# Optimization experiments

Measured on AMD Instinct MI355X. Metric: run time of the kernel, lower is better.

The kernel has to match this reference:

```python
import math
import jax, jax.numpy as jnp
from jax import lax
import numpy as np


D_MODEL = 2048
BATCH = 8
SEQ = 2048
DEPTH = 2

GRID_W = 64
CTX_LEN = 256
MIX_WIDTH = D_MODEL
ATT_WIDTH = MIX_WIDTH // 2
ATT_V_DIM = 128
ATT_QK_DIM = 64
ATT_HEADS = ATT_WIDTH // ATT_V_DIM
MLSTM_WIDTH = MIX_WIDTH - ATT_WIDTH
MLSTM_V_DIM = 256
MLSTM_QK_DIM = 128
MLSTM_HEADS = MLSTM_WIDTH // MLSTM_V_DIM
MLSTM_CHUNK = 64
CONV_WIDTH = 3
GATE_SOFTCAP = 15.0
ROPE_BASE = 10000.0
Q_BLOCK = 128
EPS = 1e-6

IN_SPLITS = (
    ATT_HEADS * 2 * ATT_QK_DIM,
    ATT_HEADS * 2 * ATT_QK_DIM,
    ATT_WIDTH,
    ATT_WIDTH,
    MLSTM_HEADS * MLSTM_QK_DIM,
    MLSTM_HEADS * MLSTM_QK_DIM,
    MLSTM_WIDTH,
    MLSTM_WIDTH,
    MLSTM_WIDTH,
    4 * MLSTM_HEADS,
)
IN_COLS = sum(IN_SPLITS)


def rms_norm(x, w):
    xf = x.astype(jnp.float32)
    y = xf * lax.rsqrt(jnp.mean(xf * xf, axis=-1, keepdims=True) + EPS)
    return (y * w.astype(jnp.float32)).astype(x.dtype)


def split_cols(p):
    idx = np.cumsum(IN_SPLITS)[:-1].tolist()
    return jnp.split(p, idx, axis=-1)


def axial_rope_tables(n_tokens):
    rows = n_tokens // GRID_W
    row = jnp.repeat(jnp.arange(rows), GRID_W).astype(jnp.float32)
    col = jnp.tile(jnp.arange(GRID_W), rows).astype(jnp.float32)
    n_freq = ATT_QK_DIM // 4
    inv = ROPE_BASE ** (-jnp.arange(n_freq, dtype=jnp.float32) / n_freq)
    ang = jnp.concatenate([row[:, None] * inv, col[:, None] * inv], axis=-1)
    return jnp.cos(ang), jnp.sin(ang)


def apply_rope(x, cos, sin):
    xf = x.astype(jnp.float32)
    x1, x2 = xf[..., 0::2], xf[..., 1::2]
    c = cos[:, None, None, :]
    s = sin[:, None, None, :]
    out = jnp.stack([x1 * c - x2 * s, x1 * s + x2 * c], axis=-1).reshape(x.shape)
    return out.astype(x.dtype)


def diff_softmax_mix(q, k, v, lam):
    s = jnp.einsum('bqhcd,bkhcd->bhcqk', q, k).astype(jnp.float32) * (ATT_QK_DIM ** -0.5)
    p = jax.nn.softmax(s, axis=-1)
    a = p[:, :, 0] - lam * p[:, :, 1]
    return jnp.einsum('bhqk,bkhe->bqhe', a.astype(v.dtype), v)


def diff_attention_branch(lat, ctx, lam_q1, lam_k1, lam_q2, lam_k2, subln_w, layer_idx, need_ctx_out):
    q, k, v, g = lat
    qc, kc, vc, gc = ctx
    B, T = q.shape[:2]
    f32 = jnp.float32
    lam_init = 0.8 - 0.6 * math.exp(-0.3 * layer_idx)
    lam = (jnp.exp(jnp.sum(lam_q1.astype(f32) * lam_k1.astype(f32)))
           - jnp.exp(jnp.sum(lam_q2.astype(f32) * lam_k2.astype(f32))) + lam_init)
    qk_heads = lambda t: t.reshape(t.shape[0], t.shape[1], ATT_HEADS, 2, ATT_QK_DIM)
    v_heads = lambda t: t.reshape(t.shape[0], t.shape[1], ATT_HEADS, ATT_V_DIM)
    cos, sin = axial_rope_tables(T)
    q = apply_rope(qk_heads(q), cos, sin)
    k = apply_rope(qk_heads(k), cos, sin)
    kc, vc = qk_heads(kc), v_heads(vc)
    k_all = jnp.concatenate([kc, k], axis=1)
    v_all = jnp.concatenate([vc, v_heads(v)], axis=1)
    n_blocks = T // Q_BLOCK
    q_blocks = jnp.swapaxes(q.reshape(B, n_blocks, Q_BLOCK, ATT_HEADS, 2, ATT_QK_DIM), 0, 1)
    o = lax.map(lambda qb: diff_softmax_mix(qb, k_all, v_all, lam), q_blocks)
    o = jnp.swapaxes(o, 0, 1).reshape(B, T, ATT_HEADS, ATT_V_DIM)

    def finish(o, gate):
        o = rms_norm(o, subln_w) * (1.0 - lam_init)
        return o.reshape(o.shape[0], o.shape[1], ATT_WIDTH) * jax.nn.silu(gate)

    y = finish(o, g)
    yc = finish(diff_softmax_mix(qk_heads(qc), kc, vc, lam), gc) if need_ctx_out else None
    return y, yc


def short_conv(x, w, b):
    pad = CONV_WIDTH // 2
    T = x.shape[1]
    xp = jnp.pad(x, ((0, 0), (pad, pad), (0, 0)))
    y = b
    for j in range(CONV_WIDTH):
        y = y + w[j] * xp[:, j:j + T]
    return y


def mlstm_chunkwise(q, k, v, ig, lf, state):
    B, H, T, _ = q.shape
    dv = v.shape[-1]
    nc = T // MLSTM_CHUNK

    def chunks(t):
        return jnp.moveaxis(t.reshape(B, H, nc, MLSTM_CHUNK, *t.shape[3:]), 2, 0)

    tril = jnp.tril(jnp.ones((MLSTM_CHUNK, MLSTM_CHUNK), dtype=bool))

    def step(carry, xs):
        C, n, m = carry
        qc, kc, vc, ic, fc = xs
        b = jnp.cumsum(fc, axis=-1)
        logw = jnp.where(tril, b[..., :, None] - b[..., None, :] + ic[..., None, :], -jnp.inf)
        inter = b + m[..., None]
        m_row = jnp.maximum(inter, jnp.max(logw, axis=-1))
        w = jnp.exp(logw - m_row[..., None])
        s = jnp.einsum('bhld,bhsd->bhls', qc, kc) * w
        sc = jnp.exp(inter - m_row)
        numer = sc[..., None] * jnp.einsum('bhld,bhde->bhle', qc, C) + jnp.einsum('bhls,bhse->bhle', s, vc)
        denom = sc * jnp.einsum('bhld,bhd->bhl', qc, n) + jnp.sum(s, axis=-1)
        h = numer / jnp.maximum(jnp.abs(denom), jnp.exp(-m_row))[..., None]
        b_last = b[..., -1]
        g = b_last[..., None] - b + ic
        m_new = jnp.maximum(b_last + m, jnp.max(g, axis=-1))
        wk = jnp.exp(g - m_new[..., None])
        decay = jnp.exp(b_last + m - m_new)
        C_new = decay[..., None, None] * C + jnp.einsum('bhsd,bhse->bhde', wk[..., None] * kc, vc)
        n_new = decay[..., None] * n + jnp.einsum('bhs,bhsd->bhd', wk, kc)
        return (C_new, n_new, m_new), h

    state, h = lax.scan(step, state, (chunks(q), chunks(k), chunks(v), chunks(ig), chunks(lf)))
    h = jnp.moveaxis(h, 0, 2).reshape(B, H, T, dv)
    return h, state


def mlstm_branch(lat, ctx, conv_w, conv_b, i_bias, f_bias, head_norm_w, need_ctx_out):
    f32 = jnp.float32

    def prep(q, k, v, gates):
        qk = jax.nn.silu(short_conv(jnp.concatenate([q, k], axis=-1), conv_w, conv_b))
        q, k = jnp.split(qk, 2, axis=-1)
        B, T = q.shape[:2]
        heads = lambda t, d: t.reshape(B, T, MLSTM_HEADS, d).transpose(0, 2, 1, 3).astype(f32)
        q = heads(q, MLSTM_QK_DIM)
        k = heads(k, MLSTM_QK_DIM) * (MLSTM_QK_DIM ** -0.5)
        v = heads(v, MLSTM_V_DIM)
        gp = gates.astype(f32).reshape(B, T, 2, 2, MLSTM_HEADS)
        cap = lambda t: GATE_SOFTCAP * jnp.tanh(t / GATE_SOFTCAP)
        ig = cap(gp[:, :, 0] + i_bias.astype(f32))
        lf = jax.nn.log_sigmoid(cap(gp[:, :, 1] + f_bias.astype(f32)))
        return q, k, v, ig.transpose(2, 0, 3, 1), lf.transpose(2, 0, 3, 1)

    ql, kl, vl, igl, lfl = prep(lat[0], lat[1], lat[2], lat[5])
    qc, kc, vc, igc, lfc = prep(ctx[0], ctx[1], ctx[2], ctx[5])
    B = ql.shape[0]
    h_lat, h_ctx = [], []
    for d in range(2):
        flip = (lambda t: jnp.flip(t, axis=2)) if d == 1 else (lambda t: t)
        state0 = (jnp.zeros((B, MLSTM_HEADS, MLSTM_QK_DIM, MLSTM_V_DIM), f32),
                  jnp.zeros((B, MLSTM_HEADS, MLSTM_QK_DIM), f32),
                  jnp.zeros((B, MLSTM_HEADS), f32))
        hc, state = mlstm_chunkwise(flip(qc), flip(kc), flip(vc), flip(igc[d]), flip(lfc[d]), state0)
        hl, _ = mlstm_chunkwise(flip(ql), flip(kl), flip(vl), flip(igl[d]), flip(lfl[d]), state)
        h_lat.append(flip(hl))
        h_ctx.append(flip(hc))

    def finish(h, o, g):
        Bh, H, T, dv = h.shape
        h = rms_norm(h.transpose(0, 2, 1, 3), head_norm_w.reshape(H, dv)).reshape(Bh, T, H * dv)
        return h.astype(o.dtype) * jax.nn.sigmoid(o) * jax.nn.silu(g)

    y = finish(h_lat[0] + h_lat[1], lat[3], lat[4])
    yc = finish(h_ctx[0] + h_ctx[1], ctx[3], ctx[4]) if need_ctx_out else None
    return y, yc


def hybrid_layer(x, xc, mod, mod_c, w_in, w_out, norm_pre, norm_post,
                 lam_q1, lam_k1, lam_q2, lam_k2, attn_subln,
                 conv_w, conv_b, i_bias, f_bias, mlstm_norm, layer_idx, need_ctx_out):
    shift, scale, gate = jnp.split(mod, 3, axis=-1)
    shift_c, scale_c, gate_c = jnp.split(mod_c, 3, axis=-1)
    h = rms_norm(x, norm_pre) * (1.0 + scale[:, None]) + shift[:, None]
    hc = rms_norm(xc, norm_pre) * (1.0 + scale_c) + shift_c
    pl = split_cols(h @ w_in)
    pc = split_cols(hc @ w_in)
    ya, yac = diff_attention_branch(pl[:4], pc[:4], lam_q1, lam_k1, lam_q2, lam_k2,
                                    attn_subln, layer_idx, need_ctx_out)
    ym, ymc = mlstm_branch(pl[4:], pc[4:], conv_w, conv_b, i_bias, f_bias, mlstm_norm, need_ctx_out)
    y = jnp.concatenate([ya, ym], axis=-1) @ w_out
    x = x + gate[:, None] * rms_norm(y, norm_post)
    if need_ctx_out:
        yc = jnp.concatenate([yac, ymc], axis=-1) @ w_out
        xc = xc + gate_c * rms_norm(yc, norm_post)
    return x, xc


def setup_inputs(seed: int = 0) -> dict:
    key = jax.random.key(seed)
    ks = jax.random.split(key, 20)
    f32 = jnp.float32
    nrm = lambda k, shape: jax.random.normal(k, shape, dtype=f32)
    return {
        'x': nrm(ks[0], (BATCH, SEQ, D_MODEL)),
        'c': nrm(ks[1], (BATCH, D_MODEL)),
        'ctx': nrm(ks[2], (BATCH, CTX_LEN, D_MODEL)),
        'c_ctx': nrm(ks[3], (D_MODEL,)),
        'w_ada': nrm(ks[4], (DEPTH, D_MODEL, 3 * D_MODEL)) * (0.5 * D_MODEL ** -0.5),
        'b_ada': nrm(ks[5], (DEPTH, 3 * D_MODEL)) * 0.02,
        'norm_pre': 1.0 + 0.05 * nrm(ks[6], (DEPTH, D_MODEL)),
        'norm_post': 1.0 + 0.05 * nrm(ks[7], (DEPTH, D_MODEL)),
        'w_in': nrm(ks[8], (DEPTH, D_MODEL, IN_COLS)) * (D_MODEL ** -0.5),
        'w_out': nrm(ks[9], (DEPTH, MIX_WIDTH, D_MODEL)) * (MIX_WIDTH ** -0.5),
        'lam_q1': 0.1 * nrm(ks[10], (DEPTH, ATT_QK_DIM)),
        'lam_k1': 0.1 * nrm(ks[11], (DEPTH, ATT_QK_DIM)),
        'lam_q2': 0.1 * nrm(ks[12], (DEPTH, ATT_QK_DIM)),
        'lam_k2': 0.1 * nrm(ks[13], (DEPTH, ATT_QK_DIM)),
        'attn_subln': 1.0 + 0.05 * nrm(ks[14], (DEPTH, ATT_V_DIM)),
        'conv_w': nrm(ks[15], (DEPTH, CONV_WIDTH, 2 * MLSTM_HEADS * MLSTM_QK_DIM)) * (CONV_WIDTH ** -0.5),
        'conv_b': 0.02 * nrm(ks[16], (DEPTH, 2 * MLSTM_HEADS * MLSTM_QK_DIM)),
        'i_bias': 0.1 * nrm(ks[17], (DEPTH, 2, MLSTM_HEADS)),
        'f_bias': jnp.linspace(3.0, 6.0, MLSTM_HEADS, dtype=f32) + 0.1 * nrm(ks[18], (DEPTH, 2, MLSTM_HEADS)),
        'mlstm_norm': 1.0 + 0.05 * nrm(ks[19], (DEPTH, MLSTM_WIDTH)),
    }


def reference(x, c, ctx, c_ctx, w_ada, b_ada, norm_pre, norm_post, w_in, w_out,
              lam_q1, lam_k1, lam_q2, lam_k2, attn_subln, conv_w, conv_b,
              i_bias, f_bias, mlstm_norm):
    xc = ctx
    sc = jax.nn.silu(c)
    sc_ctx = jax.nn.silu(c_ctx)
    for l in range(DEPTH):
        mod = sc @ w_ada[l] + b_ada[l]
        mod_c = sc_ctx @ w_ada[l] + b_ada[l]
        x, xc = hybrid_layer(x, xc, mod, mod_c, w_in[l], w_out[l], norm_pre[l], norm_post[l],
                             lam_q1[l], lam_k1[l], lam_q2[l], lam_k2[l], attn_subln[l],
                             conv_w[l], conv_b[l], i_bias[l], f_bias[l], mlstm_norm[l],
                             l, l < DEPTH - 1)
    return x
```

## Files before the change

### kernel.hip

```cpp
#include <hip/hip_runtime.h>
#include <hip/hip_cooperative_groups.h>
#include <stdint.h>
#include <math.h>

#define DEVI __device__ __forceinline__
constexpr int LDS_PHASE_BYTES = 155648;
typedef unsigned short bf16_t;

constexpr int DM = 2048, NBATCH = 8, SEQ = 2048, CTXL = 256;
constexpr int NLAT = NBATCH * SEQ, NCTX = NBATCH * CTXL, NTOK = NLAT + NCTX;
constexpr int INC = 8208, NP = 8192, MODW = 6144;
constexpr int C_QA = 0, C_KA = 1024, C_VA = 2048, C_GA = 3072, C_QB = 4096, C_KB = 4608, C_VB = 5120, C_OB = 6144, C_GB = 7168;
constexpr float EPS = 1e-6f;

constexpr size_t MiB = (size_t)1 << 20;
constexpr size_t WS_CTL = 0, WS_MOD = 1 * MiB, WS_SC = WS_MOD + 512 * 1024, WS_ROPE = 2 * MiB, WS_GATES = 3 * MiB, WS_WOUT = 8 * MiB,
                 WS_WIN = 24 * MiB, WS_XC = 56 * MiB, WS_H = 72 * MiB, WS_HM = 144 * MiB, WS_P = 216 * MiB, WS_END = 504 * MiB;

DEVI int opaque_tid() {
    const unsigned hw = (unsigned)__builtin_amdgcn_s_getreg((5 << 11) | 4) & 63u;
    const unsigned w = *((const volatile __attribute__((address_space(3))) unsigned char*)(LDS_PHASE_BYTES + 128) + hw);
    int ln; asm volatile("v_mbcnt_lo_u32_b32 %0, -1, 0\n\tv_mbcnt_hi_u32_b32 %0, -1, %0" : "=v"(ln));
    return (int)(__builtin_amdgcn_readfirstlane(w) << 6) | ln;
}
DEVI float bf2f(bf16_t v) { return __uint_as_float(((unsigned)v) << 16); }
DEVI bf16_t f2bf(float f) { unsigned u = __float_as_uint(f); return (bf16_t)((u + 0x7fffu + ((u >> 16) & 1u)) >> 16); }
DEVI unsigned pk2(float lo, float hi) { return (unsigned)f2bf(lo) | ((unsigned)f2bf(hi) << 16); }
DEVI float row16_sum(float v) {
    v += __builtin_bit_cast(float, __builtin_amdgcn_update_dpp(0, __builtin_bit_cast(int, v), 0xB1, 0xF, 0xF, false));
    v += __builtin_bit_cast(float, __builtin_amdgcn_update_dpp(0, __builtin_bit_cast(int, v), 0x4E, 0xF, 0xF, false));
    v += __builtin_bit_cast(float, __builtin_amdgcn_update_dpp(0, __builtin_bit_cast(int, v), 0x141, 0xF, 0xF, false));
    v += __builtin_bit_cast(float, __builtin_amdgcn_update_dpp(0, __builtin_bit_cast(int, v), 0x140, 0xF, 0xF, false));
    return v;
}
DEVI float rl_f(float v, int l) { return __builtin_bit_cast(float, __builtin_amdgcn_readlane(__builtin_bit_cast(int, v), l)); }
DEVI float wave_sum(float v) { v = row16_sum(v); return (rl_f(v, 0) + rl_f(v, 16)) + (rl_f(v, 32) + rl_f(v, 48)); }
DEVI float half_sum(float v, int hi) { v = row16_sum(v); const float a = rl_f(v, 0) + rl_f(v, 16), b = rl_f(v, 32) + rl_f(v, 48); return hi ? b : a; }
DEVI float silu_f(float x) { return x / (1.f + expf(-x)); }
DEVI float sigmoid_f(float x) { return 1.f / (1.f + expf(-x)); }


DEVI void transpose_item(const float* __restrict__ W, int ldw, int K, int N, bf16_t* __restrict__ WT, float* scr, int item, int lane) {
    const int nblk = N / 32, kb = item / nblk, nb = item % nblk, k0 = 64 * kb, n0 = 32 * nb;
    float tv[32];
#pragma unroll
    for (int i = 0; i < 32; ++i) tv[i] = W[(size_t)(k0 + 2 * i + (lane >> 5)) * ldw + n0 + (lane & 31)];
#pragma unroll
    for (int i = 0; i < 32; ++i) scr[(2 * i + (lane >> 5)) * 33 + (lane & 31)] = tv[i];
    asm volatile("s_waitcnt lgkmcnt(0)" ::: "memory");
    const int c = lane & 7;
#pragma unroll
    for (int j = 0; j < 4; ++j) {
        const int n = (lane >> 3) + 8 * j; const float* s = scr + (8 * c) * 33 + n;
        uint4 o; o.x = pk2(s[0 * 33], s[1 * 33]); o.y = pk2(s[2 * 33], s[3 * 33]); o.z = pk2(s[4 * 33], s[5 * 33]); o.w = pk2(s[6 * 33], s[7 * 33]);
        *(uint4*)(WT + (size_t)(n0 + n) * K + k0 + 8 * c) = o;
    }
    asm volatile("s_waitcnt lgkmcnt(0)" ::: "memory");
}

namespace pg8 {
#define PG8_LAS __attribute__((address_space(3)))
typedef unsigned short bf16_t;
typedef short bf16x8 __attribute__((ext_vector_type(8)));
typedef float f32x4 __attribute__((ext_vector_type(4)));
typedef unsigned u32x4 __attribute__((ext_vector_type(4)));
constexpr int BM = 256, BK = 64, HALF = 128, HTB = HALF * BK * 2  , STAGE_BYTES = 8 * HTB, NXCD = 8, WGM = 8;

__host__ __device__ __forceinline__ int lds_byte(int r, int c) { const int st = (r >> 4) * 2 + (c >> 5), rr = r & 15, cc = c & 31, ob = rr * 64 + cc * 2; return st * 1024 + (ob ^ (((ob >> 9) & 1) << 5)); }
__host__ __device__ __forceinline__ void stage_rc(int b, int& R, int& C) { const int st = b / 1024, sb = b % 1024, swz = sb ^ (((sb >> 9) & 1) << 5); R = (st >> 1) * 16 + swz / 64; C = (st & 1) * 32 + (swz % 64) / 2; }
__host__ __device__ __forceinline__ int perm32(int rho) { const int n = rho >> 4, i = rho & 15; return 8 * (i >> 2) + 4 * n + (i & 3); }

struct Unit { int pm, pn; };
struct Gemm { const bf16_t* A; const bf16_t* Bt; int M, N, K; };

struct StaticOrder {
    int nM, nN, nwg, G, c;
    __host__ __device__ void init(int M, int N, int G_, int c_) { nM = M / BM; nN = N / BM; nwg = nM * nN; G = G_; c = c_; }
    __host__ __device__ bool next(int i, Unit& u) const {
        const long L = (long)i * G + c; if (L >= nwg) return false;
        int wgid = (int)L; { const int q = nwg / NXCD, r = nwg % NXCD, xcd = wgid % NXCD, off = wgid / NXCD; wgid = (xcd < r ? xcd * (q + 1) : r * (q + 1) + (xcd - r) * q) + off; }
        const int nig = WGM * nN, gid = wgid / nig, fm = gid * WGM, gsz = (nM - fm) < WGM ? (nM - fm) : WGM;
        u.pm = fm + ((wgid % nig) % gsz); u.pn = (wgid % nig) / gsz; return true;
    }
    __device__ __forceinline__ void a_ready(const Unit&) const {}
    __device__ __forceinline__ void done(const Unit&) const {}
};

__device__ __forceinline__ unsigned cvt_pk_bf16(float lo, float hi) { unsigned r; asm volatile("v_cvt_pk_bf16_f32 %0, %1, %2" : "=v"(r) : "v"(lo), "v"(hi)); return r; }

struct EpiBf16 {
    static constexpr bool PERM = true, AFTER_DRAIN = false;
    bf16_t* O; int ldc;
    __device__ __forceinline__ void operator()(const f32x4 (&acc)[2][2][4][2], const Unit& u, int wr, int wc, int fr, int fq) const {
        const int row0 = u.pm * BM + wr * 64 + fr, col0 = u.pn * BM + wc * 32 + 8 * fq;
#pragma unroll
        for (int ai = 0; ai < 2; ++ai)
#pragma unroll
            for (int m = 0; m < 4; ++m) { bf16_t* rowp = O + (size_t)(row0 + ai * HALF + m * 16) * ldc + col0;
#pragma unroll
                for (int bj = 0; bj < 2; ++bj) { const f32x4 v0 = acc[ai][bj][m][0], v1 = acc[ai][bj][m][1];
                    u32x4 w; w.x = cvt_pk_bf16(v0[0], v0[1]); w.y = cvt_pk_bf16(v0[2], v0[3]); w.z = cvt_pk_bf16(v1[0], v1[1]); w.w = cvt_pk_bf16(v1[2], v1[3]);
                    *(u32x4*)(rowp + bj * HALF) = w; } }
    }
};
struct EpiInProj {
    static constexpr bool PERM = true, AFTER_DRAIN = false;
    bf16_t* O; int ldc; const float* rope;
    __device__ __forceinline__ void operator()(const f32x4 (&acc)[2][2][4][2], const Unit& u, int wr, int wc, int fr, int fq) const {
        const int row0 = u.pm * BM + wr * 64 + fr, col0 = u.pn * BM + wc * 32 + 8 * fq;
        const bool do_rope = (u.pn < 8) && (u.pm < 64);
        const float qsc = (u.pn < 4) ? 0.18033688011112042f : 1.f;
#pragma unroll
        for (int ai = 0; ai < 2; ++ai)
#pragma unroll
            for (int m = 0; m < 4; ++m) { const int row = row0 + ai * HALF + m * 16; bf16_t* rowp = O + (size_t)row * ldc + col0;
                f32x4 cs01 = {1.f, 0.f, 1.f, 0.f}, cs23 = {1.f, 0.f, 1.f, 0.f};
                if (do_rope) { const int pos = (wc & 1) ? (row & 63) : ((row >> 6) & 31); const f32x4* rp = (const f32x4*)(rope + (size_t)(pos * 16 + 4 * fq) * 2); cs01 = rp[0]; cs23 = rp[1]; }
#pragma unroll
                for (int bj = 0; bj < 2; ++bj) { f32x4 v0 = acc[ai][bj][m][0], v1 = acc[ai][bj][m][1];
                    if (do_rope) {
                        const float a0 = v0[0] * cs01[0] - v0[1] * cs01[1], a1 = v0[0] * cs01[1] + v0[1] * cs01[0];
                        const float a2 = v0[2] * cs01[2] - v0[3] * cs01[3], a3 = v0[2] * cs01[3] + v0[3] * cs01[2];
                        const float b0 = v1[0] * cs23[0] - v1[1] * cs23[1], b1 = v1[0] * cs23[1] + v1[1] * cs23[0];
                        const float b2 = v1[2] * cs23[2] - v1[3] * cs23[3], b3 = v1[2] * cs23[3] + v1[3] * cs23[2];
                        v0 = (f32x4){a0, a1, a2, a3}; v1 = (f32x4){b0, b1, b2, b3};
                    }
                    v0 = v0 * qsc; v1 = v1 * qsc;
                    u32x4 w; w.x = cvt_pk_bf16(v0[0], v0[1]); w.y = cvt_pk_bf16(v0[2], v0[3]); w.z = cvt_pk_bf16(v1[0], v1[1]); w.w = cvt_pk_bf16(v1[2], v1[3]);
                    *(u32x4*)(rowp + bj * HALF) = w; } }
    }
};

template <class Epi, class Sched, bool ALIGN_EPI = false, bool SP2 = false>
__device__ __forceinline__ void gemm_phase(PG8_LAS unsigned char* lds, const Gemm g, const Sched& S, const Epi& E) {
    const int tid = opaque_tid(), wid = __builtin_amdgcn_readfirstlane(tid >> 6), lane = tid & 63, wr = wid >> 2, wc = wid & 3, fr = lane & 15, fq = lane >> 4;
    const int K = g.K, nt = K / BK;
    unsigned voffA[2], voffB[2];
#pragma unroll
    for (int i = 0; i < 2; ++i) { int R, C; stage_rc(tid * 16 + i * 8192, R, C); const int Rb = Epi::PERM ? ((R & ~31) + perm32(R & 31)) : R;
        voffA[i] = (unsigned)(R * K + C) * 2u; voffB[i] = (unsigned)(Rb * K + C) * 2u; }
    const size_t kstep = (size_t)(BK * 2);
    const size_t hstep = (size_t)HALF * K * 2;
    const size_t tstep = 2 * hstep;
    const unsigned ldsw = (unsigned)wid * 1024u;
    const int aoff = lds_byte(wr * 64 + fr, fq * 8), boff = lds_byte(wc * 32 + fr, fq * 8);
#define PG8_SA(b, h) (((b) * 2 + (h)) * HTB)
#define PG8_SB(b, h) ((4 + (b) * 2 + (h)) * HTB)
#define PG8_STAGE(bufoff, gbase, voff) do { _Pragma("unroll") for (int _i = 0; _i < 2; ++_i) \
        __builtin_amdgcn_global_load_lds((const unsigned*)((const char*)(gbase) + (voff)[_i]), (PG8_LAS unsigned*)(lds + (bufoff) + ldsw + _i * 8192), 16, 0, 0); } while (0)
#define PG8_LDA(dst, b, h) do { _Pragma("unroll") for (int m = 0; m < 4; ++m) _Pragma("unroll") for (int k = 0; k < 2; ++k) dst[m][k] = *(const PG8_LAS bf16x8*)(lds + PG8_SA(b, h) + aoff + m * 2048 + k * 1024); } while (0)
#define PG8_LDB(dst, b, h) do { _Pragma("unroll") for (int n = 0; n < 2; ++n) _Pragma("unroll") for (int k = 0; k < 2; ++k) dst[n][k] = *(const PG8_LAS bf16x8*)(lds + PG8_SB(b, h) + boff + n * 2048 + k * 1024); } while (0)
#define PG8_MMA(ai, bj, At, Bt) do { __builtin_amdgcn_s_setprio(1); _Pragma("unroll") for (int m = 0; m < 4; ++m) _Pragma("unroll") for (int n = 0; n < 2; ++n) _Pragma("unroll") for (int k = 0; k < 2; ++k) \
        acc[ai][bj][m][n] = __builtin_amdgcn_mfma_f32_16x16x32_bf16(Bt[n][k], At[m][k], acc[ai][bj][m][n], 0, 0, 0); __builtin_amdgcn_s_setprio(0); } while (0)
#define PG8_WAIT_V(n) asm volatile("s_waitcnt vmcnt(" #n ")" ::: "memory")
#define PG8_WAIT_L(n) asm volatile("s_waitcnt lgkmcnt(" #n ")" ::: "memory")
#define PG8_BAR __builtin_amdgcn_s_barrier()
#define PG8_SCHED __builtin_amdgcn_sched_barrier(0)
    Unit cur, nxt; int ui = 0;
    if (!S.next(0, cur)) return;
    f32x4 acc[2][2][4][2];
#pragma unroll
    for (int a = 0; a < 2; ++a)
#pragma unroll
        for (int b = 0; b < 2; ++b)
#pragma unroll
            for (int m = 0; m < 4; ++m)
#pragma unroll
                for (int n = 0; n < 2; ++n) acc[a][b][m][n] = (f32x4){0.f, 0.f, 0.f, 0.f};
    bf16x8 At[4][2], B0[2][2], B1[2][2];
    const char* cA = (const char*)g.A + (size_t)cur.pm * tstep; const char* cB = (const char*)g.Bt + (size_t)cur.pn * tstep;
    S.a_ready(cur);
    if constexpr (SP2) {
        PG8_STAGE(PG8_SB(0, 0), cB, voffB); PG8_STAGE(PG8_SB(0, 1), cB + hstep, voffB); PG8_STAGE(PG8_SA(0, 0), cA, voffA); PG8_STAGE(PG8_SA(0, 1), cA + hstep, voffA);
        if (wr == 1) PG8_BAR;
        PG8_WAIT_V(2); PG8_BAR;
        PG8_STAGE(PG8_SB(1, 0), cB + kstep, voffB); PG8_STAGE(PG8_SA(1, 0), cA + kstep, voffA); PG8_STAGE(PG8_SB(1, 1), cB + hstep + kstep, voffB);
        PG8_WAIT_V(6); PG8_BAR;
    } else {
        PG8_STAGE(PG8_SB(0, 0), cB, voffB); PG8_STAGE(PG8_SA(0, 0), cA, voffA); PG8_STAGE(PG8_SB(0, 1), cB + hstep, voffB); PG8_STAGE(PG8_SA(0, 1), cA + hstep, voffA);
        if (wr == 1) PG8_BAR;
        PG8_WAIT_V(4); PG8_BAR;
        PG8_STAGE(PG8_SB(1, 0), cB + kstep, voffB); PG8_STAGE(PG8_SA(1, 0), cA + kstep, voffA); PG8_STAGE(PG8_SB(1, 1), cB + hstep + kstep, voffB);
        PG8_WAIT_V(6); PG8_BAR;
    }
    for (;;) {
        const bool has_next = S.next(ui + 1, nxt);
        const char* nA = has_next ? (const char*)g.A + (size_t)nxt.pm * tstep : cA; const char* nB = has_next ? (const char*)g.Bt + (size_t)nxt.pn * tstep : cB;
        for (int t = 0; t < nt; t += 2) {
            const bool last = (t == nt - 2);
            const char* a1 = cA + (size_t)(t + 1) * kstep;
            const char* a2 = last ? nA : cA + (size_t)(t + 2) * kstep; const char* b2 = last ? nB : cB + (size_t)(t + 2) * kstep;
            const char* a3 = a2 + kstep; const char* b3 = b2 + kstep;
            if (last && has_next) S.a_ready(nxt);
            if constexpr (SP2) {
            PG8_LDB(B0, 0, 0); PG8_LDB(B1, 0, 1); PG8_SCHED; PG8_LDA(At, 0, 0); PG8_STAGE(PG8_SA(1, 1), a1 + hstep, voffA);
            PG8_WAIT_V(8); PG8_WAIT_L(0); PG8_BAR; PG8_MMA(0, 0, At, B0); PG8_MMA(0, 1, At, B1); PG8_BAR; PG8_SCHED;
            PG8_LDA(At, 0, 1); PG8_STAGE(PG8_SB(0, 0), b2, voffB); PG8_STAGE(PG8_SB(0, 1), b2 + hstep, voffB); PG8_STAGE(PG8_SA(0, 0), a2, voffA);
            PG8_WAIT_V(8); PG8_WAIT_L(0); PG8_BAR; PG8_MMA(1, 0, At, B0); PG8_MMA(1, 1, At, B1); PG8_BAR; PG8_SCHED;
            PG8_LDB(B0, 1, 0); PG8_LDB(B1, 1, 1); PG8_SCHED; PG8_LDA(At, 1, 0); PG8_STAGE(PG8_SA(0, 1), a2 + hstep, voffA);
            PG8_WAIT_V(8); PG8_WAIT_L(0); PG8_BAR; PG8_MMA(0, 0, At, B0); PG8_MMA(0, 1, At, B1); PG8_BAR; PG8_SCHED;
            PG8_LDA(At, 1, 1); PG8_STAGE(PG8_SB(1, 0), b3, voffB); PG8_STAGE(PG8_SB(1, 1), b3 + hstep, voffB); PG8_STAGE(PG8_SA(1, 0), a3, voffA);
            PG8_WAIT_V(8); PG8_WAIT_L(0); PG8_BAR; PG8_MMA(1, 0, At, B0); PG8_MMA(1, 1, At, B1); PG8_BAR; PG8_SCHED;
            } else {
            PG8_LDB(B0, 0, 0); PG8_SCHED; PG8_LDA(At, 0, 0); PG8_STAGE(PG8_SA(1, 1), a1 + hstep, voffA);
            PG8_WAIT_L(8); PG8_BAR; PG8_WAIT_L(0); PG8_MMA(0, 0, At, B0); PG8_BAR; PG8_SCHED;
            PG8_LDB(B1, 0, 1); PG8_STAGE(PG8_SB(0, 0), b2, voffB);
            PG8_BAR; PG8_WAIT_L(0); PG8_MMA(0, 1, At, B1); PG8_BAR;
            PG8_LDA(At, 0, 1); PG8_STAGE(PG8_SA(0, 0), a2, voffA);
            PG8_BAR; PG8_WAIT_L(0); PG8_MMA(1, 0, At, B0); PG8_BAR; PG8_SCHED;
            PG8_STAGE(PG8_SB(0, 1), b2 + hstep, voffB);
            PG8_WAIT_V(6); PG8_BAR; PG8_MMA(1, 1, At, B1); PG8_BAR;
            PG8_LDB(B0, 1, 0); PG8_SCHED; PG8_LDA(At, 1, 0); PG8_STAGE(PG8_SA(0, 1), a2 + hstep, voffA);
            PG8_WAIT_L(8); PG8_BAR; PG8_WAIT_L(0); PG8_MMA(0, 0, At, B0); PG8_BAR; PG8_SCHED;
            PG8_LDB(B1, 1, 1); PG8_STAGE(PG8_SB(1, 0), b3, voffB);
            PG8_BAR; PG8_WAIT_L(0); PG8_MMA(0, 1, At, B1); PG8_BAR;
            PG8_LDA(At, 1, 1); PG8_STAGE(PG8_SA(1, 0), a3, voffA);
            PG8_BAR; PG8_WAIT_L(0); PG8_MMA(1, 0, At, B0); PG8_BAR; PG8_SCHED;
            PG8_STAGE(PG8_SB(1, 1), b3 + hstep, voffB);
            PG8_WAIT_V(6); PG8_BAR; PG8_MMA(1, 1, At, B1); PG8_BAR;
            }
        }
        if constexpr (ALIGN_EPI) { if (wr == 0) PG8_BAR; }
        if constexpr (!Epi::AFTER_DRAIN) { E(acc, cur, wr, wc, fr, fq); S.done(cur); }
        if (!has_next) break;
#pragma unroll
        for (int a = 0; a < 2; ++a)
#pragma unroll
            for (int b = 0; b < 2; ++b)
#pragma unroll
                for (int m = 0; m < 4; ++m)
#pragma unroll
                    for (int n = 0; n < 2; ++n) acc[a][b][m][n] = (f32x4){0.f, 0.f, 0.f, 0.f};
        cur = nxt; cA = nA; cB = nB; ++ui;
        if constexpr (ALIGN_EPI) { if (wr == 1) PG8_BAR; }
    }
    PG8_WAIT_V(0);
    if constexpr (!ALIGN_EPI) { if (wr == 0) PG8_BAR; }
    PG8_BAR;
    if constexpr (Epi::AFTER_DRAIN) { E.fused(acc, cur, wr, wc, fr, fq, lds, wid, lane); S.done(cur); }
#undef PG8_SA
#undef PG8_SB
#undef PG8_STAGE
#undef PG8_LDA
#undef PG8_LDB
#undef PG8_MMA
#undef PG8_WAIT_V
#undef PG8_WAIT_L
#undef PG8_BAR
#undef PG8_SCHED
}
}

namespace att {
using bf16x8 = __attribute__((ext_vector_type(8))) short;
using s16x4  = __attribute__((ext_vector_type(4))) short;
using f32x16 = __attribute__((ext_vector_type(16))) float;
using u32x4  = __attribute__((ext_vector_type(4))) unsigned;
constexpr int NW = 8, QBLK = 32, KVBLK = 64, QROWS = 128;
constexpr float SCALE = 0.125f, QPRESCALE = SCALE * 1.4426950408889634f, THRL = 8.f;
constexpr int SHM_V = KVBLK * 128 * 2, SHM_K = KVBLK * 128 * 2, SHM_ATTN = 2 * SHM_V + 2 * SHM_K + NW * 64 * 4;
#define KSWZ(row, colB) ((row) * 256 + ((colB) ^ (((row) & 7) << 4)))
#define SBAR() __builtin_amdgcn_sched_barrier(0)
__device__ __forceinline__ int crow(int r, int hi) { return (r & 3) + 8 * (r >> 2) + 4 * hi; }
__device__ __forceinline__ unsigned cvtpk(float lo, float hi) { unsigned r; asm volatile("v_cvt_pk_bf16_f32 %0, %1, %2" : "=v"(r) : "v"(lo), "v"(hi)); return r; }
__device__ __forceinline__ void partialSM(f32x16& p0, f32x16& p1, float& mhat, f32x16& negm, float& alpha) {
  float a = fmaxf(fmaxf(p0[0], p0[1]), p1[0]), b2 = fmaxf(fmaxf(p0[2], p0[3]), p1[1]); a = fmaxf(fmaxf(a, p1[2]), p1[3]);
#pragma unroll
  for (int r = 4; r < 16; r += 4) { a = fmaxf(fmaxf(a, p0[r]), p0[r + 1]); b2 = fmaxf(fmaxf(b2, p0[r + 2]), p0[r + 3]); a = fmaxf(fmaxf(a, p1[r]), p1[r + 1]); b2 = fmaxf(fmaxf(b2, p1[r + 2]), p1[r + 3]); }
  float rm = fmaxf(a, b2);
  { auto rr = __builtin_amdgcn_permlane32_swap(__float_as_uint(rm), __float_as_uint(rm), false, false);
    rm = fmaxf(__uint_as_float(rr[0]), __uint_as_float(rr[1])); }
  alpha = 1.f;
  if (__builtin_expect(__any(rm > THRL), 0)) {
    const float dl = fmaxf(rm, 0.f); mhat += dl;
#pragma unroll
    for (int r = 0; r < 16; ++r) { p0[r] -= dl; p1[r] -= dl; }
#pragma unroll
    for (int r = 0; r < 16; ++r) negm[r] = -mhat;
    alpha = __builtin_amdgcn_exp2f(-dl);
  }
#pragma unroll
  for (int r = 0; r < 16; ++r) p0[r] = __builtin_amdgcn_exp2f(p0[r]);
}
__device__ __forceinline__ void finishSM(f32x16& p0, f32x16& p1, float alpha, float& l_reg, bf16x8& pa0, bf16x8& pa1, bf16x8& pa2, bf16x8& pa3) {
#pragma unroll
  for (int r = 0; r < 16; ++r) p1[r] = __builtin_amdgcn_exp2f(p1[r]);
  float ps = 0;
#pragma unroll
  for (int r = 0; r < 16; ++r) ps += p0[r];
#pragma unroll
  for (int r = 0; r < 16; ++r) ps += p1[r];
  { auto rr = __builtin_amdgcn_permlane32_swap(__float_as_uint(ps), __float_as_uint(ps), false, false);
    ps = __uint_as_float(rr[0]) + __uint_as_float(rr[1]); }
  l_reg = l_reg * alpha + ps;
#define PK4(P, BASE, OUT) do { unsigned a0 = cvtpk(P[BASE + 0], P[BASE + 1]), a1 = cvtpk(P[BASE + 2], P[BASE + 3]);   \
    unsigned b0 = cvtpk(P[BASE + 4], P[BASE + 5]), b1 = cvtpk(P[BASE + 6], P[BASE + 7]);                              \
    auto r0 = __builtin_amdgcn_permlane32_swap(a0, b0, false, false); auto r1 = __builtin_amdgcn_permlane32_swap(a1, b1, false, false); \
    u32x4 w = {r0[0], r1[0], r0[1], r1[1]}; OUT = *reinterpret_cast<bf16x8*>(&w); } while (0)
  PK4(p0, 0, pa0); PK4(p0, 8, pa1); PK4(p1, 0, pa2); PK4(p1, 8, pa3);
#undef PK4
}
__device__ __forceinline__ void qkt(f32x16& p0, f32x16& p1, const char* Ks, const bf16x8* qr, const f32x16& negm, int r32, int hi, int sub) {
#pragma unroll
  for (int d0 = 0; d0 < 4; ++d0) { const int cb = (sub * 64 + d0 * 16 + hi * 8) * 2;
    const bf16x8 b0 = *reinterpret_cast<const bf16x8*>(Ks + KSWZ(r32, cb));
    const bf16x8 b1 = *reinterpret_cast<const bf16x8*>(Ks + KSWZ(32 + r32, cb));
    if (d0 == 0) { p0 = __builtin_amdgcn_mfma_f32_32x32x16_bf16(b0, qr[0], negm, 0, 0, 0); p1 = __builtin_amdgcn_mfma_f32_32x32x16_bf16(b1, qr[0], negm, 0, 0, 0); }
    else { p0 = __builtin_amdgcn_mfma_f32_32x32x16_bf16(b0, qr[d0], p0, 0, 0, 0); p1 = __builtin_amdgcn_mfma_f32_32x32x16_bf16(b1, qr[d0], p1, 0, 0, 0); } }
}
__device__ __forceinline__ void qkt_lds(f32x16& p0, f32x16& p1, const char* Ks, const char* qrow  , float mh, int r32, int hi, int sub) {
#pragma unroll
  for (int r = 0; r < 16; ++r) { p0[r] = -mh; p1[r] = -mh; }
#pragma unroll
  for (int d0 = 0; d0 < 4; ++d0) { const int cb = (sub * 64 + d0 * 16 + hi * 8) * 2;
    const bf16x8 qf = *reinterpret_cast<const bf16x8*>(qrow + d0 * 32);
    const bf16x8 b0 = *reinterpret_cast<const bf16x8*>(Ks + KSWZ(r32, cb));
    const bf16x8 b1 = *reinterpret_cast<const bf16x8*>(Ks + KSWZ(32 + r32, cb));
    p0 = __builtin_amdgcn_mfma_f32_32x32x16_bf16(b0, qf, p0, 0, 0, 0);
    p1 = __builtin_amdgcn_mfma_f32_32x32x16_bf16(b1, qf, p1, 0, 0, 0); }
}
__device__ __forceinline__ void partialSM2(f32x16& p0, f32x16& p1, float& mhat, float& alpha) {
  float a = fmaxf(fmaxf(p0[0], p0[1]), p1[0]), b2 = fmaxf(fmaxf(p0[2], p0[3]), p1[1]); a = fmaxf(fmaxf(a, p1[2]), p1[3]);
#pragma unroll
  for (int r = 4; r < 16; r += 4) { a = fmaxf(fmaxf(a, p0[r]), p0[r + 1]); b2 = fmaxf(fmaxf(b2, p0[r + 2]), p0[r + 3]); a = fmaxf(fmaxf(a, p1[r]), p1[r + 1]); b2 = fmaxf(fmaxf(b2, p1[r + 2]), p1[r + 3]); }
  float rm = fmaxf(a, b2);
  { auto rr = __builtin_amdgcn_permlane32_swap(__float_as_uint(rm), __float_as_uint(rm), false, false);
    rm = fmaxf(__uint_as_float(rr[0]), __uint_as_float(rr[1])); }
  alpha = 1.f;
  if (__builtin_expect(__any(rm > THRL), 0)) {
    const float dl = fmaxf(rm, 0.f); mhat += dl;
#pragma unroll
    for (int r = 0; r < 16; ++r) { p0[r] -= dl; p1[r] -= dl; }
    alpha = __builtin_amdgcn_exp2f(-dl);
  }
#pragma unroll
  for (int r = 0; r < 16; ++r) p0[r] = __builtin_amdgcn_exp2f(p0[r]);
}
#define ATT_PK4(P, BASE, OUT) do { unsigned a0_ = cvtpk(P[BASE + 0], P[BASE + 1]), a1_ = cvtpk(P[BASE + 2], P[BASE + 3]);   \
    unsigned b0_ = cvtpk(P[BASE + 4], P[BASE + 5]), b1_ = cvtpk(P[BASE + 6], P[BASE + 7]);                              \
    auto r0_ = __builtin_amdgcn_permlane32_swap(a0_, b0_, false, false); auto r1_ = __builtin_amdgcn_permlane32_swap(a1_, b1_, false, false); \
    u32x4 w_ = {r0_[0], r1_[0], r0_[1], r1_[1]}; OUT = *reinterpret_cast<bf16x8*>(&w_); } while (0)
__device__ __forceinline__ void partialSM3(f32x16& p0, f32x16& p1, float& mhat, float& alpha, bf16x8& pa0, bf16x8& pa1, float& ps0) {
  float a = fmaxf(fmaxf(p0[0], p0[1]), p1[0]), b2 = fmaxf(fmaxf(p0[2], p0[3]), p1[1]); a = fmaxf(fmaxf(a, p1[2]), p1[3]);
#pragma unroll
  for (int r = 4; r < 16; r += 4) { a = fmaxf(fmaxf(a, p0[r]), p0[r + 1]); b2 = fmaxf(fmaxf(b2, p0[r + 2]), p0[r + 3]); a = fmaxf(fmaxf(a, p1[r]), p1[r + 1]); b2 = fmaxf(fmaxf(b2, p1[r + 2]), p1[r + 3]); }
  float rm = fmaxf(a, b2);
  { auto rr = __builtin_amdgcn_permlane32_swap(__float_as_uint(rm), __float_as_uint(rm), false, false);
    rm = fmaxf(__uint_as_float(rr[0]), __uint_as_float(rr[1])); }
  alpha = 1.f;
  if (__builtin_expect(__any(rm > THRL), 0)) {
    const float dl = fmaxf(rm, 0.f); mhat += dl;
#pragma unroll
    for (int r = 0; r < 16; ++r) { p0[r] -= dl; p1[r] -= dl; }
    alpha = __builtin_amdgcn_exp2f(-dl);
  }
  float s_ = 0.f;
#pragma unroll
  for (int r = 0; r < 16; ++r) { p0[r] = __builtin_amdgcn_exp2f(p0[r]); s_ += p0[r]; }
  ps0 = s_;
  ATT_PK4(p0, 0, pa0); ATT_PK4(p0, 8, pa1);
}
__device__ __forceinline__ void finishSM3(f32x16& p1, float alpha, float ps0, float& l_reg, bf16x8& pa2, bf16x8& pa3) {
#pragma unroll
  for (int r = 0; r < 16; ++r) p1[r] = __builtin_amdgcn_exp2f(p1[r]);
  float ps = ps0;
#pragma unroll
  for (int r = 0; r < 16; ++r) ps += p1[r];
  { auto rr = __builtin_amdgcn_permlane32_swap(__float_as_uint(ps), __float_as_uint(ps), false, false);
    ps = __uint_as_float(rr[0]) + __uint_as_float(rr[1]); }
  l_reg = l_reg * alpha + ps;
  ATT_PK4(p1, 0, pa2); ATT_PK4(p1, 8, pa3);
}
__device__ __forceinline__ int v_st(int k, int c) { const int kk = (k & ~0xC) | ((k & 4) << 1) | ((k & 8) >> 1); return ((kk >> 3) * 4 + (c >> 5)) * 512 + ((kk & 7) * 32 + (c & 31)) * 2; }
__device__ __forceinline__ int v_rd_base(int lane) { return ((lane & 3) << 3) | (((lane >> 2) & 3) << 6) | (((lane >> 4) & 1) << 5) | (((lane >> 5) & 1) << 8); }
constexpr int v_rd_off(int d0, int ks, int half) { return d0 * 512 + ks * 4096 + half * 2048; }
template <int OFF> __device__ __forceinline__ s16x4 tr_read(int vb) {
  s16x4 r; asm volatile("ds_read_b64_tr_b16 %0, %1 offset:%2" : "=&v"(r) : "v"(vb), "i"(OFF) : "memory"); return r;
}
template <int D0> __device__ __forceinline__ void pv_one(f32x16& od, int vb, bf16x8 pa0, bf16x8 pa1, bf16x8 pa2, bf16x8 pa3) {
  const s16x4 l0 = tr_read<v_rd_off(D0, 0, 0)>(vb), h0 = tr_read<v_rd_off(D0, 0, 1)>(vb), l1 = tr_read<v_rd_off(D0, 1, 0)>(vb), h1 = tr_read<v_rd_off(D0, 1, 1)>(vb);
  const s16x4 l2 = tr_read<v_rd_off(D0, 2, 0)>(vb), h2 = tr_read<v_rd_off(D0, 2, 1)>(vb), l3 = tr_read<v_rd_off(D0, 3, 0)>(vb), h3 = tr_read<v_rd_off(D0, 3, 1)>(vb);
  asm volatile("s_waitcnt lgkmcnt(0)" ::: "memory"); SBAR();
#define PK(L, H) (bf16x8){L[0], L[1], L[2], L[3], H[0], H[1], H[2], H[3]}
  od = __builtin_amdgcn_mfma_f32_32x32x16_bf16(pa0, PK(l0, h0), od, 0, 0, 0);
  od = __builtin_amdgcn_mfma_f32_32x32x16_bf16(pa1, PK(l1, h1), od, 0, 0, 0);
  od = __builtin_amdgcn_mfma_f32_32x32x16_bf16(pa2, PK(l2, h2), od, 0, 0, 0);
  od = __builtin_amdgcn_mfma_f32_32x32x16_bf16(pa3, PK(l3, h3), od, 0, 0, 0);
#undef PK
}
__device__ __forceinline__ void pv_d0(f32x16* o, int vb, bf16x8 pa0, bf16x8 pa1, bf16x8 pa2, bf16x8 pa3) {
  pv_one<0>(o[0], vb, pa0, pa1, pa2, pa3); pv_one<1>(o[1], vb, pa0, pa1, pa2, pa3); pv_one<2>(o[2], vb, pa0, pa1, pa2, pa3); pv_one<3>(o[3], vb, pa0, pa1, pa2, pa3);
}
__device__ __forceinline__ long ktile_row(int b, int t) { return t < 4 ? (long)(NLAT + b * CTXL + 64 * t) : (long)(b * SEQ + 64 * (t - 4)); }

constexpr int QROWS2 = 256, QT_ROWB = 272, QT_OFF = 2 * SHM_V + 2 * SHM_K + NW * 64 * 4, SHM_ATTN2 = QT_OFF + NW * 32 * QT_ROWB;
static_assert(SHM_ATTN2 <= LDS_PHASE_BYTES, "attention LDS map");
__device__ __forceinline__ void attn_unit2(const bf16_t* __restrict__ Pm, bf16_t* __restrict__ Y, long qrow0, int b, int hh, int NT, float lam, float lam_init,
                                           const float* __restrict__ subln, char* lds) {
  const int tid = opaque_tid(), wid = __builtin_amdgcn_readfirstlane(tid >> 6), lane = tid & 63, r32 = lane & 31, hi = lane >> 5;
  char* V_lds = lds; char* K_lds = lds + 2 * SHM_V;
  float* ws = (float*)(lds + 2 * SHM_V + 2 * SHM_K) + wid * 64; float* li_l = ws; float* al_l = ws + 32;
  char* qt = lds + QT_OFF + wid * (32 * QT_ROWB);
  const long wrow0 = qrow0 + wid * QBLK;
#pragma unroll
  for (int c8 = 0; c8 < 8; ++c8) { const int row = c8 * 4 + (lane >> 4), ch = lane & 15;
    *(uint4*)(qt + row * QT_ROWB + ch * 16) = *(const uint4*)(Pm + (wrow0 + row) * NP + C_QA + hh * 128 + ch * 8); }
  float mh0 = 0.f, mh1 = 0.f, l0 = 0.f, l1 = 0.f; f32x16 o0[4] = {}, o1[4] = {};
  const int vb0 = (int)(uintptr_t)V_lds + v_rd_base(lane);
  const unsigned ldsb = (unsigned)(uintptr_t)lds + (unsigned)(wid * 2048);
#define SDMA(t, bb) do { const char* tb_ = (const char*)(Pm + ktile_row(b, (t)) * NP + hh * 128); int ln_ = lane; asm volatile("" : "+v"(ln_)); \
    _Pragma("unroll") for (int i2 = 0; i2 < 2; ++i2) { const int sl = (wid * 2 + i2) * 64 + ln_; \
      const int krow = sl >> 4, kch = (sl & 15) ^ (krow & 7); const int kof = (krow * NP + C_KA + kch * 8) * 2; \
      const int kk = (sl >> 7) * 8 + ((sl & 31) >> 2), vc = ((sl >> 5) & 3) * 32 + (sl & 3) * 8, vk = (kk & ~0xC) | ((kk & 4) << 1) | ((kk & 8) >> 1); const int vof = (vk * NP + C_VA + vc) * 2; \
    __builtin_amdgcn_global_load_lds((const unsigned*)(tb_ + vof), (__attribute__((address_space(3))) unsigned*)(ldsb + (unsigned)((bb) * SHM_V + i2 * 1024)), 16, 0, 0); \
    __builtin_amdgcn_global_load_lds((const unsigned*)(tb_ + kof), (__attribute__((address_space(3))) unsigned*)(ldsb + (unsigned)(2 * SHM_V + (bb) * SHM_K + i2 * 1024)), 16, 0, 0); } } while (0)
#define RESC(o, a) do { if (__any((a) < 1.f)) { if (hi == 0) al_l[r32] = (a); asm volatile("s_waitcnt lgkmcnt(0)" ::: "memory"); \
    _Pragma("unroll") for (int r = 0; r < 16; ++r) { const float f_ = al_l[crow(r, hi)]; _Pragma("unroll") for (int d = 0; d < 4; ++d) o[d][r] *= f_; asm volatile("" ::: "memory"); } } } while (0)
  f32x16 pA1, pB1; float alA, alB, psA, psB; bf16x8 aA0, aA1, aB0, aB1, pa2, pa3;
  const char* qA = qt + r32 * QT_ROWB + (hi * 8) * 2; const char* qB = qA + 128;
  SDMA(0, 0); asm volatile("s_waitcnt vmcnt(0)" ::: "memory"); __syncthreads();
  { f32x16 t0; SBAR(); qkt_lds(t0, pA1, K_lds, qA, mh0, r32, hi, 0); partialSM3(t0, pA1, mh0, alA, aA0, aA1, psA); SBAR(); }
  if (1 < NT) SDMA(1, 1);
  { f32x16 t0; SBAR(); qkt_lds(t0, pB1, K_lds, qB, mh1, r32, hi, 1); finishSM3(pA1, alA, psA, l0, pa2, pa3); SBAR();
    pv_d0(o0, vb0, aA0, aA1, pa2, pa3); partialSM3(t0, pB1, mh1, alB, aB0, aB1, psB); SBAR(); }
  asm volatile("s_waitcnt vmcnt(0)" ::: "memory"); __syncthreads();
  for (int t = 1; t < NT; ++t) {
    const int cur = t & 1, prev = cur ^ 1;
    { f32x16 t0; SBAR(); qkt_lds(t0, pA1, K_lds + cur * SHM_K, qA, mh0, r32, hi, 0); RESC(o1, alB); finishSM3(pB1, alB, psB, l1, pa2, pa3); SBAR();
      pv_d0(o1, vb0 + prev * SHM_V, aB0, aB1, pa2, pa3); partialSM3(t0, pA1, mh0, alA, aA0, aA1, psA); SBAR(); }
    __syncthreads();
    if (t + 1 < NT) SDMA(t + 1, prev);
    RESC(o0, alA);
    { f32x16 t0; SBAR(); qkt_lds(t0, pB1, K_lds + cur * SHM_K, qB, mh1, r32, hi, 1); finishSM3(pA1, alA, psA, l0, pa2, pa3); SBAR();
      pv_d0(o0, vb0 + cur * SHM_V, aA0, aA1, pa2, pa3); partialSM3(t0, pB1, mh1, alB, aB0, aB1, psB); SBAR(); }
    asm volatile("s_waitcnt vmcnt(0)" ::: "memory"); __syncthreads();
  }
  RESC(o1, alB); finishSM3(pB1, alB, psB, l1, pa2, pa3); SBAR();
  pv_d0(o1, vb0 + ((NT - 1) & 1) * SHM_V, aB0, aB1, pa2, pa3);
  if (hi == 0) { li_l[r32] = l0; al_l[r32] = l1; } asm volatile("s_waitcnt lgkmcnt(0)" ::: "memory");
#pragma unroll
  for (int c8 = 0; c8 < 8; ++c8) { const int row = c8 * 4 + (lane >> 4), ch = lane & 15;
    *(uint4*)(qt + row * QT_ROWB + ch * 16) = *(const uint4*)(Pm + (wrow0 + row) * NP + C_GA + hh * 128 + ch * 8); }
  float ss[16];
#pragma unroll
  for (int r = 0; r < 16; ++r) { const float ra = __builtin_amdgcn_rcpf(li_l[crow(r, hi)]), rb = lam * __builtin_amdgcn_rcpf(al_l[crow(r, hi)]); float a = 0.f;
#pragma unroll
    for (int d0 = 0; d0 < 4; ++d0) { o0[d0][r] = o0[d0][r] * ra - o1[d0][r] * rb; a += o0[d0][r] * o0[d0][r]; }
    ss[r] = a; }
#pragma unroll
  for (int r = 0; r < 16; ++r) {
    ss[r] = rsqrtf(half_sum(ss[r], hi) * (1.f / 128.f) + EPS) * (1.f - lam_init);
  }
  float sw[4];
#pragma unroll
  for (int d0 = 0; d0 < 4; ++d0) sw[d0] = subln[d0 * 32 + r32];
  asm volatile("s_waitcnt vmcnt(0) lgkmcnt(0)" ::: "memory");
#pragma unroll
  for (int r = 0; r < 16; ++r) { bf16_t* tp = (bf16_t*)(qt + crow(r, hi) * QT_ROWB) + r32;
#pragma unroll
    for (int d0 = 0; d0 < 4; ++d0) { const float g = bf2f(tp[d0 * 32]); tp[d0 * 32] = f2bf(o0[d0][r] * ss[r] * sw[d0] * (g / (1.f + __expf(-g)))); } }
  asm volatile("s_waitcnt lgkmcnt(0)" ::: "memory");
#pragma unroll
  for (int c8 = 0; c8 < 8; ++c8) { const int row = c8 * 4 + (lane >> 4), ch = lane & 15;
    *(uint4*)(Y + (wrow0 + row) * DM + hh * 128 + ch * 8) = *(const uint4*)(qt + row * QT_ROWB + ch * 16); }
  asm volatile("s_waitcnt lgkmcnt(0)" ::: "memory");
#undef SDMA
#undef RESC
}
__device__ __forceinline__ void attn_phase(const bf16_t* __restrict__ Pm, bf16_t* __restrict__ Y, const float* lq1, const float* lk1, const float* lq2, const float* lk2,
                                           const float* __restrict__ subln, float lam_init, bool ctx_out, unsigned* qcnt  ,
                                           volatile __attribute__((address_space(3))) unsigned* bcast, char* lds) {
  const int tid = opaque_tid(), lane = tid & 63;
  const float lam = rl_f(expf(wave_sum(lq1[lane] * lk1[lane])) - expf(wave_sum(lq2[lane] * lk2[lane])) + lam_init, 0);
  const int G = gridDim.x, bx = blockIdx.x; const int vcu = (G % 8 == 0) ? (bx % 8) * (G / 8) + bx / 8 : bx;
  const int g0 = (G == 256) ? (vcu >> 5) : (bx & 7);
  const int nun = 64 + (ctx_out ? 8 : 0);
  for (int gi = 0; gi < 8; ++gi) {
    const int g = (g0 + gi) & 7;
    for (;;) {
      if (tid == 0) bcast[0] = __hip_atomic_fetch_add(qcnt + 64 * g, 1u, __ATOMIC_RELAXED, __HIP_MEMORY_SCOPE_AGENT);
      __syncthreads();
      const int u = (int)bcast[0];
      __syncthreads();
      if (u >= nun) break;
      if (u < 64) { const int bh = g * 8 + (u >> 3), qb = u & 7, b = bh >> 3, hh = bh & 7; attn_unit2(Pm, Y, (long)b * SEQ + qb * QROWS2, b, hh, 36, lam, lam_init, subln, lds); }
      else { const int bh = g * 8 + (u - 64), b = bh >> 3, hh = bh & 7; attn_unit2(Pm, Y, (long)NLAT + b * CTXL, b, hh, 4, lam, lam_init, subln, lds); }
    }
  }
}
#undef KSWZ
#undef SBAR
}

namespace mls {
using bf16x8 = __attribute__((ext_vector_type(8))) short;
using s16x4  = __attribute__((ext_vector_type(4))) short;
using f32x4  = __attribute__((ext_vector_type(4))) float;
constexpr int QSTRB = 272, SSTRB = 144;
constexpr int VSTRB = 528;
constexpr int L_Q = 0, L_K = L_Q + 64 * QSTRB, L_V = L_K + 64 * QSTRB, L_S = L_V + 64 * VSTRB, L_CT = L_S + 64 * SSTRB, L_SM = L_CT + 256 * QSTRB, L_END = L_SM + 8192;
static_assert(L_END <= LDS_PHASE_BYTES && (L_K % 16) == 0 && (L_V % 16) == 0 && (L_S % 16) == 0 && (L_CT % 16) == 0 && (L_SM % 16) == 0, "mlstm LDS map");
__device__ __forceinline__ f32x4 mfma16(bf16x8 a, bf16x8 b, f32x4 c) { return __builtin_amdgcn_mfma_f32_16x16x32_bf16(a, b, c, 0, 0, 0); }
struct TrPair { s16x4 lo, hi; };
__device__ __forceinline__ TrPair tr_issue(unsigned addr, int rsb) {
  TrPair t;
  asm volatile("ds_read_b64_tr_b16 %0, %1" : "=&v"(t.lo) : "v"(addr) : "memory");
  asm volatile("ds_read_b64_tr_b16 %0, %1" : "=&v"(t.hi) : "v"(addr + 4u * (unsigned)rsb) : "memory");
  return t;
}
__device__ __forceinline__ bf16x8 tr_pack(const TrPair& t) { return (bf16x8){t.lo[0], t.lo[1], t.lo[2], t.lo[3], t.hi[0], t.hi[1], t.hi[2], t.hi[3]}; }
#define TR_PIN(t) asm volatile("" : "+v"((t).lo), "+v"((t).hi))
__device__ __forceinline__ float wave_scan_incl(float v) {
  v += __builtin_bit_cast(float, __builtin_amdgcn_update_dpp(0, __builtin_bit_cast(int, v), 0x111, 0xF, 0xF, false));
  v += __builtin_bit_cast(float, __builtin_amdgcn_update_dpp(0, __builtin_bit_cast(int, v), 0x112, 0xF, 0xF, false));
  v += __builtin_bit_cast(float, __builtin_amdgcn_update_dpp(0, __builtin_bit_cast(int, v), 0x114, 0xF, 0xF, false));
  v += __builtin_bit_cast(float, __builtin_amdgcn_update_dpp(0, __builtin_bit_cast(int, v), 0x118, 0xF, 0xF, false));
  v += __builtin_bit_cast(float, __builtin_amdgcn_update_dpp(0, __builtin_bit_cast(int, v), 0x142, 0xA, 0xF, false));
  v += __builtin_bit_cast(float, __builtin_amdgcn_update_dpp(0, __builtin_bit_cast(int, v), 0x143, 0xC, 0xF, false));
  return v;
}
__device__ __forceinline__ float fast_tanh(float x) { return 1.f - 2.f * __builtin_amdgcn_rcpf(1.f + __expf(2.f * x)); }

__device__ __forceinline__ void tr_v4(unsigned base, TrPair& a0, TrPair& a1, TrPair& b0, TrPair& b1, TrPair& c0, TrPair& c1, TrPair& d0, TrPair& d1) {
  asm volatile(
    "ds_read_b64_tr_b16 %0, %16\n\tds_read_b64_tr_b16 %1, %16 offset:2112\n\tds_read_b64_tr_b16 %2, %16 offset:16896\n\tds_read_b64_tr_b16 %3, %16 offset:19008\n\t"
    "ds_read_b64_tr_b16 %4, %16 offset:32\n\tds_read_b64_tr_b16 %5, %16 offset:2144\n\tds_read_b64_tr_b16 %6, %16 offset:16928\n\tds_read_b64_tr_b16 %7, %16 offset:19040\n\t"
    "ds_read_b64_tr_b16 %8, %16 offset:64\n\tds_read_b64_tr_b16 %9, %16 offset:2176\n\tds_read_b64_tr_b16 %10, %16 offset:16960\n\tds_read_b64_tr_b16 %11, %16 offset:19072\n\t"
    "ds_read_b64_tr_b16 %12, %16 offset:96\n\tds_read_b64_tr_b16 %13, %16 offset:2208\n\tds_read_b64_tr_b16 %14, %16 offset:16992\n\tds_read_b64_tr_b16 %15, %16 offset:19104\n\t"
    "s_waitcnt lgkmcnt(0)"
    : "=&v"(a0.lo), "=&v"(a0.hi), "=&v"(a1.lo), "=&v"(a1.hi), "=&v"(b0.lo), "=&v"(b0.hi), "=&v"(b1.lo), "=&v"(b1.hi),
      "=&v"(c0.lo), "=&v"(c0.hi), "=&v"(c1.lo), "=&v"(c1.hi), "=&v"(d0.lo), "=&v"(d0.hi), "=&v"(d1.lo), "=&v"(d1.hi)
    : "v"(base) : "memory");
}
__device__ __forceinline__ bf16x8 scale_frag(const TrPair& t, const float4 wa, const float4 wb) {
  const float f0 = bf2f((bf16_t)t.lo[0]) * wa.x, f1 = bf2f((bf16_t)t.lo[1]) * wa.y, f2 = bf2f((bf16_t)t.lo[2]) * wa.z, f3 = bf2f((bf16_t)t.lo[3]) * wa.w;
  const float f4 = bf2f((bf16_t)t.hi[0]) * wb.x, f5 = bf2f((bf16_t)t.hi[1]) * wb.y, f6 = bf2f((bf16_t)t.hi[2]) * wb.z, f7 = bf2f((bf16_t)t.hi[3]) * wb.w;
  return __builtin_bit_cast(bf16x8, make_uint4(pk2(f0, f1), pk2(f2, f3), pk2(f4, f5), pk2(f6, f7)));
}

__device__ __forceinline__ void mlstm_unit(const bf16_t* __restrict__ Pm, const bf16_t* __restrict__ QKC  , const float* __restrict__ GATES,
                                           bf16_t* __restrict__ HM, const float* __restrict__ i_bias, const float* __restrict__ f_bias,
                                           int b, int head, int dir, bool ctx_out, char* lds) {
  const int tid = opaque_tid(), wid = __builtin_amdgcn_readfirstlane(tid >> 6), lane = tid & 63, lr = lane & 15, kg = lane >> 4;
  char* q_lds = lds + L_Q; char* k_lds = lds + L_K; char* v_lds = lds + L_V; char* s_lds = lds + L_S; char* ct_lds = lds + L_CT;
  float* bl = (float*)(lds + L_SM); float* bsp = bl + 64; float* av = bsp + 64; float* wkl = av + 64; float* qn = wkl + 64; float* nvec = qn + 64; float* rs = nvec + 128; float* npart = rs + 1024;
  const unsigned lds0 = (unsigned)(uintptr_t)lds;
  const unsigned trq = (unsigned)((8 * kg + (lr >> 2)) * QSTRB + (4 * (lr & 3)) * 2), trv = (unsigned)((8 * kg + (lr >> 2)) * VSTRB + (4 * (lr & 3)) * 2);
  if (tid < 128) nvec[tid] = 0.f;
  const float ibias = i_bias[dir * 4 + head], fbias = f_bias[dir * 4 + head];
  const int chg = tid & 31, rg = tid >> 5; const bool isk = chg >= 16;
  const int qkcol = 1024 + (isk ? 512 : 0) + head * 128 + (chg & 15) * 8;
  const int vrow = tid >> 3, vch = tid & 7;
  uint4 pq0, pq1, pq2, pq3, pv0, pv1, pv2, pv3; float pgi, pgf;
#define MLS_LOAD(c_) do { const int c__ = (c_); const bool ic_ = c__ < 4; const int T_ = ic_ ? CTXL : SEQ, cc_ = ic_ ? c__ : c__ - 4; \
    const long rb_ = ic_ ? (long)(NLAT + b * CTXL) : (long)b * SEQ; const int t0_ = dir ? (T_ - 64 * (cc_ + 1)) : 64 * cc_; \
    { const bf16_t* qp_ = QKC + (rb_ + t0_ + rg) * DM + qkcol; pq0 = *(const uint4*)qp_; pq1 = *(const uint4*)(qp_ + 16 * DM); pq2 = *(const uint4*)(qp_ + 32 * DM); pq3 = *(const uint4*)(qp_ + 48 * DM); } \
    { const uint4* vp_ = (const uint4*)(Pm + (rb_ + t0_ + vrow) * NP + C_VB + head * 256 + vch * 32); pv0 = vp_[0]; pv1 = vp_[1]; pv2 = vp_[2]; pv3 = vp_[3]; } \
    const float* gr_ = GATES + (rb_ + t0_ + (dir ? 63 - lane : lane)) * 16; pgi = gr_[dir * 4 + head]; pgf = gr_[8 + dir * 4 + head]; } while (0)
  MLS_LOAD(0);
  f32x4 Cacc[16];
#pragma unroll
  for (int e = 0; e < 16; ++e) Cacc[e] = (f32x4){0.f, 0.f, 0.f, 0.f};
  float gprev = 0.f;
  __syncthreads();
  for (int c = 0; c < 36; ++c) {
    const bool isctx = c < 4; const int T = isctx ? CTXL : SEQ, cc = isctx ? c : c - 4;
    const long rowbase = isctx ? (long)(NLAT + b * CTXL) : (long)b * SEQ;
    const int t0 = dir ? (T - 64 * (cc + 1)) : 64 * cc;
    const bool need_h = ctx_out || !isctx;
    float gamma, wk_l;
    {
      const float igv = 15.f * fast_tanh((pgi + ibias) * (1.f / 15.f));
      const float fc = 15.f * fast_tanh((pgf + fbias) * (1.f / 15.f));
      const float lfv = fminf(fc, 0.f) - __logf(1.f + __expf(-fabsf(fc)));
      const float bcum = wave_scan_incl(lfv);
      const float b63 = __builtin_bit_cast(float, __builtin_amdgcn_readlane(__builtin_bit_cast(int, bcum), 63));
      gamma = __expf(b63); wk_l = __expf(b63 - bcum + igv);
      if (wid == 0) { bl[lane] = bcum; bsp[lane] = bcum - igv; av[lane] = __expf(bcum); wkl[lane] = wk_l; }
      if (c > 0 && tid < 128) nvec[tid] = gprev * nvec[tid] + (npart[tid] + npart[128 + tid]) + (npart[256 + tid] + npart[384 + tid]);
    }
#pragma unroll
    for (int eblk = 0; eblk < 16; ++eblk) { uint2 w_; w_.x = pk2(Cacc[eblk][0], Cacc[eblk][1]); w_.y = pk2(Cacc[eblk][2], Cacc[eblk][3]);
      *(uint2*)(ct_lds + (eblk * 16 + lr) * QSTRB + (wid * 16 + 4 * kg) * 2) = w_; }
    { char* dst = (isk ? k_lds : q_lds) + (chg & 15) * 16;
      *(uint4*)(dst + (dir ? 63 - rg : rg) * QSTRB) = pq0; *(uint4*)(dst + (dir ? 47 - rg : rg + 16) * QSTRB) = pq1;
      *(uint4*)(dst + (dir ? 31 - rg : rg + 32) * QSTRB) = pq2; *(uint4*)(dst + (dir ? 15 - rg : rg + 48) * QSTRB) = pq3; }
    { char* dst = v_lds + (dir ? 63 - vrow : vrow) * VSTRB + vch * 64;
      *(uint4*)dst = pv0; *(uint4*)(dst + 16) = pv1; *(uint4*)(dst + 32) = pv2; *(uint4*)(dst + 48) = pv3; }
    if (c + 1 < 36) MLS_LOAD(c + 1);
    __syncthreads();
    if (need_h) {
      const int lblk = wid >> 1;
#pragma unroll
      for (int u2 = 0; u2 < 2; ++u2) {
        const int sblk = 2 * (wid & 1) + u2;
        if (sblk <= lblk) {
          f32x4 acc = {0.f, 0.f, 0.f, 0.f};
#pragma unroll
          for (int ks = 0; ks < 4; ++ks) {
            const bf16x8 ka = *(const bf16x8*)(k_lds + (sblk * 16 + lr) * QSTRB + (ks * 32 + 8 * kg) * 2);
            const bf16x8 qb = *(const bf16x8*)(q_lds + (lblk * 16 + lr) * QSTRB + (ks * 32 + 8 * kg) * 2);
            acc = mfma16(ka, qb, acc);
          }
          const int l = lblk * 16 + lr; const float blv = bl[l];
          float v4[4]; float sum = 0.f;
#pragma unroll
          for (int r = 0; r < 4; ++r) { const int sidx = sblk * 16 + 4 * kg + r; const float w = (sidx <= l) ? __expf(blv - bsp[sidx]) : 0.f; v4[r] = acc[r] * w; sum += v4[r]; }
          uint2 w; w.x = pk2(v4[0], v4[1]); w.y = pk2(v4[2], v4[3]);
          *(uint2*)(s_lds + l * SSTRB + (sblk * 16 + 4 * kg) * 2) = w;
          rs[(sblk * 4 + kg) * 64 + l] = sum;
        } else if ((lblk == 0 && sblk == 1) || (lblk == 2 && sblk == 3)) {
          uint2 z_; z_.x = 0u; z_.y = 0u; asm volatile("" : "+v"(z_.x), "+v"(z_.y));
          *(uint2*)(s_lds + (lblk * 16 + lr) * SSTRB + (sblk * 16 + 4 * kg) * 2) = z_;
        }
      }
      { const int l = tid >> 3, part = tid & 7; float a = 0.f;
        const unsigned* qp = (const unsigned*)(q_lds + l * QSTRB + part * 32);
#pragma unroll
        for (int i = 0; i < 8; ++i) { const unsigned wd = qp[i]; a += __uint_as_float(wd << 16) * nvec[part * 16 + 2 * i] + __uint_as_float(wd & 0xffff0000u) * nvec[part * 16 + 2 * i + 1]; }
        a += __builtin_bit_cast(float, __builtin_amdgcn_update_dpp(0, __builtin_bit_cast(int, a), 0xB1, 0xF, 0xF, false));
        a += __builtin_bit_cast(float, __builtin_amdgcn_update_dpp(0, __builtin_bit_cast(int, a), 0x4E, 0xF, 0xF, false));
        a += __builtin_bit_cast(float, __builtin_amdgcn_update_dpp(0, __builtin_bit_cast(int, a), 0x141, 0xF, 0xF, false));
        if (part == 0) qn[l] = a; }
    }
    __syncthreads();
    if (need_h) {
      const int lblk = wid >> 1, l = lblk * 16 + lr, eh = wid & 1;
      float d = av[l] * qn[l];
      for (int sb = 0; sb <= lblk; ++sb) d += (rs[(sb * 4 + 0) * 64 + l] + rs[(sb * 4 + 1) * 64 + l]) + (rs[(sb * 4 + 2) * 64 + l] + rs[(sb * 4 + 3) * 64 + l]);
      const float a_l = av[l], dinv = 1.f / fmaxf(fabsf(d), 1.f);
      bf16x8 qb[4];
#pragma unroll
      for (int ks = 0; ks < 4; ++ks) qb[ks] = *(const bf16x8*)(q_lds + l * QSTRB + (ks * 32 + 8 * kg) * 2);
      const bf16x8 sb0 = *(const bf16x8*)(s_lds + l * SSTRB + (8 * kg) * 2);
      bf16x8 sb1 = sb0; if (lblk >= 2) sb1 = *(const bf16x8*)(s_lds + l * SSTRB + (32 + 8 * kg) * 2);
      const int t = dir ? (t0 + 63 - l) : (t0 + l);
      bf16_t* hp = HM + ((size_t)dir * NTOK + rowbase + t) * 1024 + head * 256 + eh * 128 + 4 * kg;
#pragma unroll
      for (int half = 0; half < 2; ++half) {
        TrPair a0, a1, b0, b1, c0, c1, d0, d1;
        tr_v4(lds0 + L_V + trv + (unsigned)((eh * 8 + half * 4) * 32), a0, a1, b0, b1, c0, c1, d0, d1);
        __builtin_amdgcn_sched_barrier(0);
#define MLS_HTILE(ti, VA0, VA1) do { const int eblk = eh * 8 + half * 4 + (ti); f32x4 acc1 = {0.f, 0.f, 0.f, 0.f}, acc2 = {0.f, 0.f, 0.f, 0.f}; \
          _Pragma("unroll") for (int ks = 0; ks < 4; ++ks) { const bf16x8 ca = *(const bf16x8*)(ct_lds + (eblk * 16 + lr) * QSTRB + (ks * 32 + 8 * kg) * 2); acc1 = mfma16(ca, qb[ks], acc1); } \
          acc2 = mfma16(tr_pack(VA0), sb0, acc2); if (lblk >= 2) acc2 = mfma16(tr_pack(VA1), sb1, acc2); \
          uint2 w_; w_.x = pk2((a_l * acc1[0] + acc2[0]) * dinv, (a_l * acc1[1] + acc2[1]) * dinv); w_.y = pk2((a_l * acc1[2] + acc2[2]) * dinv, (a_l * acc1[3] + acc2[3]) * dinv); \
          *(uint2*)(hp + (half * 4 + (ti)) * 16) = w_; } while (0)
        MLS_HTILE(0, a0, a1); MLS_HTILE(1, b0, b1); MLS_HTILE(2, c0, c1); MLS_HTILE(3, d0, d1);
#undef MLS_HTILE
      }
    }
    {
      bf16x8 kA0, kA1;
      { TrPair ka0, ka1; const unsigned ak = lds0 + L_K + trq + (unsigned)(wid * 32);
        asm volatile("ds_read_b64_tr_b16 %0, %4\n\tds_read_b64_tr_b16 %1, %4 offset:1088\n\tds_read_b64_tr_b16 %2, %4 offset:8704\n\tds_read_b64_tr_b16 %3, %4 offset:9792\n\ts_waitcnt lgkmcnt(0)"
                     : "=&v"(ka0.lo), "=&v"(ka0.hi), "=&v"(ka1.lo), "=&v"(ka1.hi) : "v"(ak) : "memory");
        const float4 w0 = *(const float4*)(wkl + 8 * kg), w1 = *(const float4*)(wkl + 8 * kg + 4), w2 = *(const float4*)(wkl + 32 + 8 * kg), w3 = *(const float4*)(wkl + 36 + 8 * kg);
        kA0 = scale_frag(ka0, w0, w1); kA1 = scale_frag(ka1, w2, w3); }
#pragma unroll
      for (int q4 = 0; q4 < 4; ++q4) {
        TrPair a0, a1, b0, b1, c0, c1, d0, d1;
        tr_v4(lds0 + L_V + trv + (unsigned)(q4 * 128), a0, a1, b0, b1, c0, c1, d0, d1);
        __builtin_amdgcn_sched_barrier(0);
#define MLS_CUPD(ti, V0, V1) do { f32x4 cc_ = Cacc[q4 * 4 + (ti)] * gamma; cc_ = mfma16(kA0, tr_pack(V0), cc_); cc_ = mfma16(kA1, tr_pack(V1), cc_); Cacc[q4 * 4 + (ti)] = cc_; } while (0)
        MLS_CUPD(0, a0, a1); MLS_CUPD(1, b0, b1); MLS_CUPD(2, c0, c1); MLS_CUPD(3, d0, d1);
#undef MLS_CUPD
      }
      { const int dd = tid & 127, sq = tid >> 7; float a = 0.f; const bf16_t* kp = (const bf16_t*)k_lds + (sq * 16) * (QSTRB / 2) + dd;
#pragma unroll
        for (int si = 0; si < 16; ++si) a += bf2f(kp[si * (QSTRB / 2)]) * wkl[sq * 16 + si];
        npart[sq * 128 + dd] = a; }
      gprev = gamma;
    }
    __syncthreads();
  }
#undef MLS_LOAD
}
__device__ __forceinline__ void qkconv_phase(const bf16_t* __restrict__ Pm, bf16_t* __restrict__ QKC, const float* __restrict__ conv_w, const float* __restrict__ conv_b) {
  const int tid = opaque_tid(), lane = tid & 63, wave = tid >> 6;
  const int gw = blockIdx.x * 8 + wave, ngw = gridDim.x * 8;
  const int half = gw & 1, c0 = half * 512 + lane * 8;
  float cw0[8], cw1[8], cw2[8], cbv[8];
#pragma unroll
  for (int i = 0; i < 8; ++i) { cw0[i] = conv_w[c0 + i]; cw1[i] = conv_w[1024 + c0 + i]; cw2[i] = conv_w[2048 + c0 + i]; cbv[i] = conv_b[c0 + i]; }
  const float osc = half ? 0.08838834764831845f : 1.f;
  for (int it = gw >> 1; it < NTOK / 8; it += ngw >> 1) {
    const int r0 = it * 8; const bool isl = r0 < NLAT; const int seq0 = isl ? (r0 / SEQ) * SEQ : NLAT + ((r0 - NLAT) / CTXL) * CTXL, T = isl ? SEQ : CTXL;
    uint4 x[10];
#pragma unroll
    for (int r = 0; r < 10; ++r) { const int t = r0 - seq0 - 1 + r; x[r] = (t >= 0 && t < T) ? *(const uint4*)(Pm + (size_t)(seq0 + t) * NP + C_QB + c0) : make_uint4(0u, 0u, 0u, 0u); }
#pragma unroll
    for (int r = 0; r < 8; ++r) {
      const unsigned a0[4] = {x[r].x, x[r].y, x[r].z, x[r].w}, a1[4] = {x[r + 1].x, x[r + 1].y, x[r + 1].z, x[r + 1].w}, a2[4] = {x[r + 2].x, x[r + 2].y, x[r + 2].z, x[r + 2].w};
      float o[8];
#pragma unroll
      for (int i = 0; i < 8; ++i) {
        const float v0 = (i & 1) ? __uint_as_float(a0[i >> 1] & 0xffff0000u) : __uint_as_float(a0[i >> 1] << 16);
        const float v1 = (i & 1) ? __uint_as_float(a1[i >> 1] & 0xffff0000u) : __uint_as_float(a1[i >> 1] << 16);
        const float v2 = (i & 1) ? __uint_as_float(a2[i >> 1] & 0xffff0000u) : __uint_as_float(a2[i >> 1] << 16);
        const float z = cbv[i] + cw0[i] * v0 + cw1[i] * v1 + cw2[i] * v2;
        o[i] = osc * z / (1.f + __expf(-z));
      }
      uint4 w; w.x = pk2(o[0], o[1]); w.y = pk2(o[2], o[3]); w.z = pk2(o[4], o[5]); w.w = pk2(o[6], o[7]);
      *(uint4*)(QKC + (size_t)(r0 + r) * DM + 1024 + c0) = w;
    }
  }
}
__device__ __forceinline__ void mlstm_phase(const bf16_t* __restrict__ Pm, const bf16_t* __restrict__ QKC, const float* __restrict__ GATES, bf16_t* __restrict__ HM,
                                            const float* __restrict__ i_bias, const float* __restrict__ f_bias, bool ctx_out, char* lds) {
  const int G = gridDim.x, bx = blockIdx.x;
  if (G == 256) { const int vcu = (bx % 8) * 32 + bx / 8; if ((vcu & 31) < 8) { const int u = (vcu >> 5) * 8 + (vcu & 31); mlstm_unit(Pm, QKC, GATES, HM, i_bias, f_bias, u >> 3, (u >> 1) & 3, u & 1, ctx_out, lds); } }
  else for (int u = bx; u < 64; u += G) mlstm_unit(Pm, QKC, GATES, HM, i_bias, f_bias, u >> 3, (u >> 1) & 3, u & 1, ctx_out, lds);
}
}

DEVI void mod_unit(int unit, const float* __restrict__ c, const float* __restrict__ c_ctx, const float* __restrict__ w_ada, const float* __restrict__ b_ada, float* __restrict__ MOD, float* ldsf) {
    const int tid = opaque_tid(), ci = tid & 63, kgp = tid >> 6;
    const int l = unit / 96, cb = unit % 96;
    float* sc = ldsf; float* red = ldsf + 9 * DM;
    for (int i = tid; i < 9 * DM; i += 512) { const float v = (i < 8 * DM) ? c[i] : c_ctx[i - 8 * DM]; sc[i] = silu_f(v); }
    __syncthreads();
    float acc[9];
#pragma unroll
    for (int r = 0; r < 9; ++r) acc[r] = 0.f;
    const float* w = w_ada + (size_t)l * DM * MODW + cb * 64 + ci;
#pragma unroll 32
    for (int k = kgp * 256; k < kgp * 256 + 256; ++k) {
        const float wv = w[(size_t)k * MODW];
#pragma unroll
        for (int r = 0; r < 9; ++r) acc[r] += sc[r * DM + k] * wv;
    }
#pragma unroll
    for (int r = 0; r < 9; ++r) red[(kgp * 9 + r) * 64 + ci] = acc[r];
    __syncthreads();
    for (int idx = tid; idx < 9 * 64; idx += 512) {
        const int r = idx >> 6, cc = idx & 63; float s = 0.f;
#pragma unroll
        for (int g = 0; g < 8; ++g) s += red[(g * 9 + r) * 64 + cc];
        MOD[(size_t)(l * 9 + r) * MODW + cb * 64 + cc] = s + b_ada[l * MODW + cb * 64 + cc];
    }
    __syncthreads();
}
DEVI void transpose_items(const float* __restrict__ W, int ldw, int K, int N, bf16_t* __restrict__ WT, float* scr, int gw, int ngw, int lane) {
    const int nitems = (K / 64) * (N / 32);
    for (int it = gw; it < nitems; it += ngw) transpose_item(W, ldw, K, N, WT, scr, it, lane);
}
DEVI void finish_row(const bf16_t* __restrict__ P, const bf16_t* __restrict__ HM, const float* __restrict__ mnorm, bf16_t* __restrict__ Y, int row, int lane) {
#pragma unroll
    for (int head = 0; head < 4; ++head) {
        const int col = head * 256 + 4 * lane;
        const uint2 a = *(const uint2*)(HM + (size_t)row * 1024 + col), c = *(const uint2*)(HM + ((size_t)NTOK + row) * 1024 + col);
        float h[4];
        h[0] = __uint_as_float(a.x << 16) + __uint_as_float(c.x << 16); h[1] = __uint_as_float(a.x & 0xffff0000u) + __uint_as_float(c.x & 0xffff0000u);
        h[2] = __uint_as_float(a.y << 16) + __uint_as_float(c.y << 16); h[3] = __uint_as_float(a.y & 0xffff0000u) + __uint_as_float(c.y & 0xffff0000u);
        const float ss = wave_sum(h[0] * h[0] + h[1] * h[1] + h[2] * h[2] + h[3] * h[3]);
        const float r = rsqrtf(ss * (1.f / 256.f) + EPS);
        const uint2 ov = *(const uint2*)(P + (size_t)row * NP + C_OB + col), gv = *(const uint2*)(P + (size_t)row * NP + C_GB + col);
        const float o[4] = {__uint_as_float(ov.x << 16), __uint_as_float(ov.x & 0xffff0000u), __uint_as_float(ov.y << 16), __uint_as_float(ov.y & 0xffff0000u)};
        const float g[4] = {__uint_as_float(gv.x << 16), __uint_as_float(gv.x & 0xffff0000u), __uint_as_float(gv.y << 16), __uint_as_float(gv.y & 0xffff0000u)};
        const float4 w = *(const float4*)(mnorm + col);
        const float wv[4] = {w.x, w.y, w.z, w.w};
        float y[4];
#pragma unroll
        for (int e = 0; e < 4; ++e) y[e] = h[e] * r * wv[e] * sigmoid_f(o[e]) * silu_f(g[e]);
        uint2 out; out.x = pk2(y[0], y[1]); out.y = pk2(y[2], y[3]);
        *(uint2*)(Y + (size_t)row * DM + 1024 + col) = out;
    }
}
DEVI void load_row(const float* __restrict__ xr, float4 (&v)[8], int lane) {
#pragma unroll
    for (int j = 0; j < 8; ++j) v[j] = ((const float4*)xr)[lane + 64 * j];
}
DEVI void post_regs(float4 (&v)[8], const bf16_t* __restrict__ y2row, const float* __restrict__ gate, const float* __restrict__ npost, float* __restrict__ orow, int lane) {
    uint2 yv[8]; float ss = 0.f;
#pragma unroll
    for (int j = 0; j < 8; ++j) {
        yv[j] = *(const uint2*)(y2row + 4 * (lane + 64 * j));
        const float y0 = __uint_as_float(yv[j].x << 16), y1 = __uint_as_float(yv[j].x & 0xffff0000u), y2 = __uint_as_float(yv[j].y << 16), y3 = __uint_as_float(yv[j].y & 0xffff0000u);
        ss += y0 * y0 + y1 * y1 + y2 * y2 + y3 * y3;
    }
    ss = wave_sum(ss);
    const float rstd = rsqrtf(ss * (1.f / DM) + EPS);
#pragma unroll
    for (int j = 0; j < 8; ++j) {
        const int k0 = 4 * (lane + 64 * j);
        const float4 gt = *(const float4*)(gate + k0), w = *(const float4*)(npost + k0);
        const float y0 = __uint_as_float(yv[j].x << 16), y1 = __uint_as_float(yv[j].x & 0xffff0000u), y2 = __uint_as_float(yv[j].y << 16), y3 = __uint_as_float(yv[j].y & 0xffff0000u);
        v[j].x += gt.x * (y0 * rstd * w.x); v[j].y += gt.y * (y1 * rstd * w.y); v[j].z += gt.z * (y2 * rstd * w.z); v[j].w += gt.w * (y3 * rstd * w.w);
        *(float4*)(orow + k0) = v[j];
        asm volatile("" ::: "memory");
    }
}
DEVI void norm_regs(const float4 (&v)[8], const float* __restrict__ shift, const float* __restrict__ scale, const float* __restrict__ npre, bf16_t* __restrict__ hrow, char* trow, int lane) {
    float ss = 0.f;
#pragma unroll
    for (int j = 0; j < 8; ++j) ss += v[j].x * v[j].x + v[j].y * v[j].y + v[j].z * v[j].z + v[j].w * v[j].w;
    ss = wave_sum(ss);
    const float rstd = rsqrtf(ss * (1.f / DM) + EPS);
#pragma unroll
    for (int j = 0; j < 8; ++j) {
        const int k0 = 4 * (lane + 64 * j);
        const float4 w = *(const float4*)(npre + k0), sh = *(const float4*)(shift + k0), sc = *(const float4*)(scale + k0);
        uint2 o;
        o.x = pk2(v[j].x * rstd * w.x * (1.f + sc.x) + sh.x, v[j].y * rstd * w.y * (1.f + sc.y) + sh.y);
        o.y = pk2(v[j].z * rstd * w.z * (1.f + sc.z) + sh.z, v[j].w * rstd * w.w * (1.f + sc.w) + sh.w);
        *(uint2*)(hrow + k0) = o; *(uint2*)(trow + k0 * 2) = o;
        asm volatile("" ::: "memory");
    }
}
constexpr int NT_ROWB = (DM + 8) * 2;
template <bool POST>
DEVI void norm_phase(const float* __restrict__ xlat, const float* __restrict__ xctx, const bf16_t* __restrict__ Y2, const float* __restrict__ mod_post, const float* __restrict__ npost,
                     float* olat, float* octx, const float* __restrict__ mod_n, const float* __restrict__ npre, const float* __restrict__ wg, bf16_t* __restrict__ H,
                     float* __restrict__ GATES, char* lds) {
    typedef short bf16x8 __attribute__((ext_vector_type(8))); typedef float f32x4 __attribute__((ext_vector_type(4)));
    const int tid = opaque_tid(), lane = tid & 63, wave = tid >> 6, lr = lane & 15, kgp = lane >> 4;
    char* tile = lds; float* red = (float*)(lds + 8 * NT_ROWB);
    bf16x8 bfrag[8];
    {
        const float* wp = wg + (size_t)(wave * 256 + 8 * kgp) * INC + lr;
#pragma unroll
        for (int ks = 0; ks < 8; ++ks) {
            unsigned w4[4];
#pragma unroll
            for (int q = 0; q < 4; ++q) { w4[q] = pk2(wp[0], wp[INC]); wp += 2 * INC; asm volatile("" : "+v"(wp)); }
            wp += (size_t)24 * INC; asm volatile("" : "+v"(wp));
            bfrag[ks] = __builtin_bit_cast(bf16x8, make_uint4(w4[0], w4[1], w4[2], w4[3]));
        }
    }
    for (int grp = blockIdx.x; grp < NTOK / 8; grp += gridDim.x) {
        const int row = grp * 8 + wave; const bool isl = row < NLAT; const int b = isl ? row / SEQ : 8;
        {
            float4 v[8];
            load_row(isl ? xlat + (size_t)row * DM : xctx + (size_t)(row - NLAT) * DM, v, lane);
            if (POST) post_regs(v, Y2 + (size_t)row * DM, mod_post + (size_t)b * MODW + 2 * DM, npost, isl ? olat + (size_t)row * DM : octx + (size_t)(row - NLAT) * DM, lane);
            norm_regs(v, mod_n + (size_t)b * MODW, mod_n + (size_t)b * MODW + DM, npre, H + (size_t)row * DM, tile + wave * NT_ROWB, lane);
        }
        __syncthreads();
        f32x4 acc = {0.f, 0.f, 0.f, 0.f};
#pragma unroll
        for (int ks = 0; ks < 8; ++ks) {
            bf16x8 af = {0, 0, 0, 0, 0, 0, 0, 0};
            if (lr < 8) af = *(const bf16x8*)(tile + lr * NT_ROWB + (wave * 256 + ks * 32 + 8 * kgp) * 2);
            acc = __builtin_amdgcn_mfma_f32_16x16x32_bf16(af, bfrag[ks], acc, 0, 0, 0);
        }
        if (kgp < 2) {
#pragma unroll
            for (int r = 0; r < 4; ++r) red[(wave * 8 + 4 * kgp + r) * 16 + lr] = acc[r];
        }
        __syncthreads();
        if (tid < 128) { const int rr = tid >> 4, cc = tid & 15; float sum = 0.f;
#pragma unroll
            for (int w8 = 0; w8 < 8; ++w8) sum += red[(w8 * 8 + rr) * 16 + cc];
            GATES[(size_t)(grp * 8 + rr) * 16 + cc] = sum; }
    }
    __syncthreads();
}

#define XB_TMO      128
#define XB_XCNT(j)  (256  + 64 * (j))
#define XB_XSUB(j)  (1280 + 64 * (j))
#define XB_XGEN(j)  (2304 + 64 * (j))
#define XB_TOP      3328
#define XB_TOPGEN   3392
#define XCD_BAR_WORDS 3456
#define XB_SPIN_CAP (1u << 18)

__device__ __forceinline__ unsigned xb_ld(unsigned* p)              { return __hip_atomic_load(p, __ATOMIC_RELAXED, __HIP_MEMORY_SCOPE_AGENT); }
__device__ __forceinline__ unsigned xb_add(unsigned* p, unsigned v) { return __hip_atomic_fetch_add(p, v, __ATOMIC_RELAXED, __HIP_MEMORY_SCOPE_AGENT); }
__device__ __forceinline__ unsigned xb_xcc_id() { return (unsigned)__builtin_amdgcn_s_getreg((3 << 11) | 20) & 0xFu; }
#define XB_SPIN(cond, bar) do { unsigned _sp = 0; while (cond) { __builtin_amdgcn_s_sleep(1); \
    if ((++_sp & 255u) == 0u) { if (xb_ld(&(bar)[XB_TMO])) break; if (_sp > XB_SPIN_CAP) { atomicAdd(&(bar)[XB_TMO], 1u); break; } } } } while (0)

struct XcdBarrier {
    unsigned* bar; unsigned x;
    volatile __attribute__((address_space(3))) unsigned* st;
};

__device__ __forceinline__ XcdBarrier xcd_barrier_post(unsigned* bar, volatile __attribute__((address_space(3))) unsigned* st) {
    XcdBarrier b; b.bar = bar; b.x = xb_xcc_id(); b.st = st;
    if (threadIdx.x == 0) (void)xb_add(&bar[XB_XCNT(b.x)], 1u);
    return b;
}
__device__ __forceinline__ void xcd_barrier_complete(unsigned* bar, unsigned x, unsigned& nloc, unsigned& nx) {
    const unsigned G = gridDim.x * gridDim.y * gridDim.z;
    unsigned sum, cnt, mine, sp = 0u;
    for (;;) {
        sum = 0u; cnt = 0u; mine = 0u;
#pragma unroll
        for (unsigned j = 0; j < 16; ++j) { const unsigned c = xb_ld(&bar[XB_XCNT(j)]); sum += c; cnt += (c > 0u) ? 1u : 0u; mine = (j == x) ? c : mine; }
        if (sum == G) break;
        __builtin_amdgcn_s_sleep(1);
        if ((++sp & 255u) == 0u) { if (xb_ld(&bar[XB_TMO])) break; if (sp > XB_SPIN_CAP) { atomicAdd(&bar[XB_TMO], 1u); break; } }
    }
    nloc = mine > 0u ? mine : 1u; nx = cnt > 0u ? cnt : 1u;
}

__device__ __forceinline__ void xcd_barrier(const XcdBarrier& b) {
    asm volatile("s_waitcnt vmcnt(0)" ::: "memory");
    __syncthreads();
    if (threadIdx.x == 0) {
        unsigned* bar = b.bar;
        __builtin_amdgcn_s_waitcnt(0);
        unsigned nloc = b.st[0], nx = b.st[1];
        if (nloc == 0u) { xcd_barrier_complete(bar, b.x, nloc, nx); b.st[0] = nloc; b.st[1] = nx; }
        const unsigned old = xb_add(&bar[XB_XSUB(b.x)], 1u);
        const unsigned gen = old / nloc;
        if (old + 1u == (gen + 1u) * nloc) {
            __builtin_amdgcn_fence(__ATOMIC_RELEASE, "agent");
            asm volatile("s_waitcnt vmcnt(0)" ::: "memory");
            const unsigned og = xb_add(&bar[XB_TOP], 1u);
            const unsigned tg = og / nx;
            if (og + 1u == (tg + 1u) * nx) xb_add(&bar[XB_TOPGEN], 1u);
            else XB_SPIN(xb_ld(&bar[XB_TOPGEN]) == tg, bar);
            __builtin_amdgcn_fence(__ATOMIC_ACQUIRE, "agent");
            xb_add(&bar[XB_XGEN(b.x)], 1u);
            asm volatile("s_waitcnt vmcnt(0)" ::: "memory");
        } else {
            XB_SPIN(xb_ld(&bar[XB_XGEN(b.x)]) == gen, bar);
            __builtin_amdgcn_fence(__ATOMIC_ACQUIRE, "agent");
            asm volatile("s_waitcnt vmcnt(0)" ::: "memory");
        }
    }
    __syncthreads();
}

namespace cg = cooperative_groups;
#ifndef PROBE_DUP
#define PROBE_DUP 0
#endif
#define DUPN(k) ((PROBE_DUP == (k)) ? 2 : 1)
constexpr int MEGA_LDS = LDS_PHASE_BYTES + 256;
struct MegaArgs { const float* in[20]; float* out; unsigned char* ws; };
DEVI const float* karg_in(int i) { const char* kp = (const char*)__builtin_amdgcn_kernarg_segment_ptr(); asm volatile("" : "+s"(kp)); return *(const float* const*)(kp + 8 * i); }
DEVI unsigned char* karg_ws() { const char* kp = (const char*)__builtin_amdgcn_kernarg_segment_ptr(); asm volatile("" : "+s"(kp)); return *(unsigned char* const*)(kp + 168); }
DEVI float* karg_out() { const char* kp = (const char*)__builtin_amdgcn_kernarg_segment_ptr(); asm volatile("" : "+s"(kp)); return *(float* const*)(kp + 160); }
typedef const __attribute__((address_space(4))) MegaArgs* KArgP;
DEVI KArgP kargs() {
    const unsigned long long p = (unsigned long long)__builtin_amdgcn_kernarg_segment_ptr();
    unsigned lo = (unsigned)p, hi = (unsigned)(p >> 32);
    asm volatile("" : "+s"(lo), "+s"(hi));
    lo = __builtin_amdgcn_readfirstlane(lo); hi = __builtin_amdgcn_readfirstlane(hi);
    return (KArgP)(((unsigned long long)hi << 32) | lo);
}
#define LAS3 __attribute__((address_space(3)))
__global__ __launch_bounds__(512, 2) void mega_fwd(MegaArgs a_unused) {
    (void)a_unused;
    extern __shared__ __attribute__((aligned(16))) unsigned char lds[];
    cg::grid_group grid = cg::this_grid();
    { volatile LAS3 unsigned* MISC = (volatile LAS3 unsigned*)((LAS3 unsigned char*)lds + LDS_PHASE_BYTES);
      if (threadIdx.x < 64) MISC[threadIdx.x] = 0u;
      __syncthreads();
      if ((threadIdx.x & 63) == 0) ((volatile LAS3 unsigned char*)MISC)[128 + ((unsigned)__builtin_amdgcn_s_getreg((5 << 11) | 4) & 63u)] = (unsigned char)(threadIdx.x >> 6);
      __syncthreads();
      (void)xcd_barrier_post((unsigned*)(kargs()->ws + WS_CTL) + 4096, MISC + 8); }
#define GRID_BAR() do { XcdBarrier b_; b_.bar = (unsigned*)(kargs()->ws + WS_CTL) + 4096; b_.x = xb_xcc_id(); b_.st = (volatile LAS3 unsigned*)((LAS3 unsigned char*)lds + LDS_PHASE_BYTES) + 8; xcd_barrier(b_); } while (0)
#define PHASE_IDS const int G = gridDim.x; const int tid = opaque_tid(), lane = tid & 63, wave = tid >> 6, gw = blockIdx.x * 8 + wave, ngw = G * 8; (void)tid; (void)lane; (void)gw; (void)ngw; float* scr = (float*)lds + wave * (64 * 33); (void)scr
#define WSP(T, off) ((T*)(A->ws + (off)))

    { PHASE_IDS; KArgP A = kargs();
      const float* w_in = A->in[8]; const float* w_out = A->in[9]; bf16_t* WIN = WSP(bf16_t, WS_WIN); bf16_t* WOUT = WSP(bf16_t, WS_WOUT); float* ROPE = WSP(float, WS_ROPE);
      for (int u = blockIdx.x; u < 192; u += G) mod_unit(u, A->in[1], A->in[3], A->in[4], A->in[5], WSP(float, WS_MOD), (float*)lds);
      for (int i = blockIdx.x * 512 + tid; i < 1024; i += G * 512) { const int pos = i >> 4, f = i & 15; const float inv = powf(10000.f, -(float)f / 16.f); const float ang = (float)pos * inv;
          ROPE[2 * i] = cosf(ang); ROPE[2 * i + 1] = sinf(ang); }
      {
          const bool light = (G == 256) && ((int)blockIdx.x < 192);
          const int nv = (G == 256) ? (light ? 5 : 9) : 1, v0 = (G == 256) ? (light ? gw * 5 : 192 * 8 * 5 + (gw - 192 * 8) * 9) : gw, nvw = (G == 256) ? 12288 : ngw;
          for (int q = 0; q < nv; ++q) {
              const int vw_ = v0 + q;
              for (int it = vw_; it < 12288; it += nvw) {
                  if (it < 8192) transpose_item(w_in, INC, DM, NP, WIN, scr, it, lane);
                  else if (it < 10240) transpose_item(w_out, DM, DM, DM, WOUT, scr, it - 8192, lane);
                  else transpose_item(w_out + (size_t)DM * DM, DM, DM, DM, WOUT + (size_t)DM * DM, scr, it - 10240, lane);
              }
          }
      } }
    grid.sync();
    { KArgP A = kargs();
      norm_phase<false>(A->in[0], A->in[2], nullptr, nullptr, nullptr, nullptr, nullptr, WSP(float, WS_MOD), A->in[6], A->in[8] + NP, WSP(bf16_t, WS_H), WSP(float, WS_GATES), (char*)lds); }
    GRID_BAR();
    for (int l = 0; l < 2; ++l) {
        for (int rep_ = 0; rep_ < DUPN(2); ++rep_)
        { KArgP A = kargs();
          pg8::Gemm g{WSP(bf16_t, WS_H), WSP(bf16_t, WS_WIN), NTOK, NP, DM}; pg8::StaticOrder S; S.init(NTOK, NP, (int)gridDim.x, (int)blockIdx.x); pg8::EpiInProj E{WSP(bf16_t, WS_P), NP, WSP(float, WS_ROPE)};
          pg8::gemm_phase<pg8::EpiInProj, pg8::StaticOrder, true, true>((PG8_LAS unsigned char*)lds, g, S, E); }
        GRID_BAR();
        { KArgP A = kargs(); mls::qkconv_phase(WSP(bf16_t, WS_P), WSP(bf16_t, WS_H), A->in[15] + (size_t)l * 3 * 1024, A->in[16] + l * 1024); }
        GRID_BAR();
        { KArgP A = kargs(); mls::mlstm_phase(WSP(bf16_t, WS_P), WSP(bf16_t, WS_H), WSP(float, WS_GATES), WSP(bf16_t, WS_HM), A->in[17] + l * 8, A->in[18] + l * 8, l == 0, (char*)lds); }
        { KArgP A = kargs(); const float lam_init = l == 0 ? 0.2f : 0.35550906759f;
          att::attn_phase(WSP(bf16_t, WS_P), WSP(bf16_t, WS_H), A->in[10] + l * 64, A->in[11] + l * 64, A->in[12] + l * 64, A->in[13] + l * 64, A->in[14] + l * 128, lam_init, l == 0,
                          WSP(unsigned, WS_CTL) + 8192 + l * 512, (volatile LAS3 unsigned*)((LAS3 unsigned char*)lds + LDS_PHASE_BYTES) + 16, (char*)lds); }
        GRID_BAR();
        { PHASE_IDS; KArgP A = kargs(); const bf16_t* P = WSP(bf16_t, WS_P); const bf16_t* HM = WSP(bf16_t, WS_HM); bf16_t* Y = WSP(bf16_t, WS_H); const float* mn = A->in[19] + l * 1024;
          const int nrows = l == 0 ? NTOK : NLAT; for (int row = gw; row < nrows; row += ngw) finish_row(P, HM, mn, Y, row, lane); }
        GRID_BAR();
        for (int rep_ = 0; rep_ < DUPN(5); ++rep_)
        { KArgP A = kargs(); const int M = l == 0 ? NTOK : NLAT;
          pg8::Gemm g{WSP(bf16_t, WS_H), WSP(bf16_t, WS_WOUT) + (size_t)l * DM * DM, M, DM, DM}; pg8::StaticOrder S; S.init(M, DM, (int)gridDim.x, (int)blockIdx.x); pg8::EpiBf16 E{WSP(bf16_t, WS_HM), DM};
          pg8::gemm_phase<pg8::EpiBf16, pg8::StaticOrder, true, true>((PG8_LAS unsigned char*)lds, g, S, E); }
        if (l == 0) { PHASE_IDS; KArgP A = kargs(); const float* w_in1 = A->in[8] + (size_t)DM * INC; bf16_t* WIN = WSP(bf16_t, WS_WIN);
            const int nbusy = (NTOK / 256) * (DM / 256) - 2 * G;
            if (nbusy >= 0 && nbusy < G) { if ((int)blockIdx.x >= nbusy) transpose_items(w_in1, INC, DM, NP, WIN, scr, ((int)blockIdx.x - nbusy) * 8 + wave, (G - nbusy) * 8, lane); }
            else transpose_items(w_in1, INC, DM, NP, WIN, scr, gw, ngw, lane);
        }
        GRID_BAR();
        if (l == 0) {
            { KArgP A = kargs(); float* MOD = WSP(float, WS_MOD);
              norm_phase<true>(A->in[0], A->in[2], WSP(bf16_t, WS_HM), MOD, A->in[7], A->out, WSP(float, WS_XC), MOD + (size_t)9 * MODW, A->in[6] + DM, A->in[8] + (size_t)DM * INC + NP, WSP(bf16_t, WS_H), WSP(float, WS_GATES), (char*)lds); }
            GRID_BAR();
        } else { PHASE_IDS; KArgP A = kargs(); float* out = A->out; const bf16_t* Y2 = WSP(bf16_t, WS_HM); const float* mod_l = WSP(float, WS_MOD) + (size_t)9 * MODW; const float* npost = A->in[7] + DM;
            for (int row = gw; row < NLAT; row += ngw) {
                float4 v[8];
                load_row(out + (size_t)row * DM, v, lane);
                post_regs(v, Y2 + (size_t)row * DM, mod_l + (size_t)(row / SEQ) * MODW + 2 * DM, npost, out + (size_t)row * DM, lane);
            }
        }
    }
}

extern "C" void kernel_launch(void* const* d_in, const int* in_sizes, int n_in, void* d_out, int out_size, void* d_ws, size_t ws_size, hipStream_t stream) {
    (void)in_sizes; (void)n_in; (void)out_size; (void)ws_size;
    static int grid_blocks = 0;
    if (!grid_blocks) {
        int dev = 0, cus = 0, per_cu = 0;
        (void)hipGetDevice(&dev);
        (void)hipDeviceGetAttribute(&cus, hipDeviceAttributeMultiprocessorCount, dev);
        (void)hipFuncSetAttribute((const void*)mega_fwd, hipFuncAttributeMaxDynamicSharedMemorySize, MEGA_LDS);
        (void)hipOccupancyMaxActiveBlocksPerMultiprocessor(&per_cu, (const void*)mega_fwd, 512, MEGA_LDS);
        if (per_cu < 1) per_cu = 1;
        if (per_cu > 1) per_cu = 1;
        grid_blocks = cus * per_cu;
    }
    (void)hipMemsetAsync((char*)d_ws + WS_CTL, 0, 65536, stream);
    MegaArgs a{};
    for (int i = 0; i < 20; ++i) a.in[i] = (const float*)d_in[i];
    a.out = (float*)d_out; a.ws = (unsigned char*)d_ws;
    void* args[] = {&a};
    (void)hipLaunchCooperativeKernel((const void*)mega_fwd, dim3(grid_blocks), dim3(512), args, (size_t)MEGA_LDS, stream);
}
```

Before: 2.648 ms.

## Fuse attention and mLSTM finish into a queued mixer phase and restructure prologue

Attention work, the mLSTM finish and the row-normalization finish now share one mixer queue. Per-batch completion counters replace a grid barrier, so finish rows can start as soon as their mLSTM units are done. The prologue is reworked as well: the mod projection becomes a K-split float4 kernel that accumulates with atomics into a zeroed buffer, transposes use 64x64 tiles, the gate weights are pre-packed to bf16, and the initial grid.sync is swapped for the XCD barrier. Other edits include faster sigmoid/silu and bf16 packing, a higher softmax rescale threshold, and a new final post phase. Together these add spin-wait and ordering risk plus a larger memset.

```diff
diff --git a/kernel.hip b/kernel.hip
--- a/kernel.hip
+++ b/kernel.hip
@@ -14,7 +14,7 @@
 constexpr float EPS = 1e-6f;
 
 constexpr size_t MiB = (size_t)1 << 20;
-constexpr size_t WS_CTL = 0, WS_MOD = 1 * MiB, WS_SC = WS_MOD + 512 * 1024, WS_ROPE = 2 * MiB, WS_GATES = 3 * MiB, WS_WOUT = 8 * MiB,
+constexpr size_t WS_CTL = 0, WS_MOD = 1 * MiB, WS_SC = WS_MOD + 512 * 1024, WS_ROPE = 2 * MiB, WS_WGT = 2 * MiB + 65536  , WS_GATES = 3 * MiB, WS_WOUT = 8 * MiB,
                  WS_WIN = 24 * MiB, WS_XC = 56 * MiB, WS_H = 72 * MiB, WS_HM = 144 * MiB, WS_P = 216 * MiB, WS_END = 504 * MiB;
 
 DEVI int opaque_tid() {
@@ -25,7 +25,7 @@
 }
 DEVI float bf2f(bf16_t v) { return __uint_as_float(((unsigned)v) << 16); }
 DEVI bf16_t f2bf(float f) { unsigned u = __float_as_uint(f); return (bf16_t)((u + 0x7fffu + ((u >> 16) & 1u)) >> 16); }
-DEVI unsigned pk2(float lo, float hi) { return (unsigned)f2bf(lo) | ((unsigned)f2bf(hi) << 16); }
+DEVI unsigned pk2(float lo, float hi) { typedef float f32x2_ __attribute__((ext_vector_type(2))); typedef __bf16 bf16x2_ __attribute__((ext_vector_type(2))); const f32x2_ v = {lo, hi}; return __builtin_bit_cast(unsigned, __builtin_convertvector(v, bf16x2_)); }
 DEVI float row16_sum(float v) {
     v += __builtin_bit_cast(float, __builtin_amdgcn_update_dpp(0, __builtin_bit_cast(int, v), 0xB1, 0xF, 0xF, false));
     v += __builtin_bit_cast(float, __builtin_amdgcn_update_dpp(0, __builtin_bit_cast(int, v), 0x4E, 0xF, 0xF, false));
@@ -36,23 +36,23 @@
 DEVI float rl_f(float v, int l) { return __builtin_bit_cast(float, __builtin_amdgcn_readlane(__builtin_bit_cast(int, v), l)); }
 DEVI float wave_sum(float v) { v = row16_sum(v); return (rl_f(v, 0) + rl_f(v, 16)) + (rl_f(v, 32) + rl_f(v, 48)); }
 DEVI float half_sum(float v, int hi) { v = row16_sum(v); const float a = rl_f(v, 0) + rl_f(v, 16), b = rl_f(v, 32) + rl_f(v, 48); return hi ? b : a; }
-DEVI float silu_f(float x) { return x / (1.f + expf(-x)); }
-DEVI float sigmoid_f(float x) { return 1.f / (1.f + expf(-x)); }
+DEVI float sigmoid_f(float x) { return __builtin_amdgcn_rcpf(1.f + __expf(-x)); }
+DEVI float silu_f(float x) { return x * sigmoid_f(x); }
 
 
 DEVI void transpose_item(const float* __restrict__ W, int ldw, int K, int N, bf16_t* __restrict__ WT, float* scr, int item, int lane) {
-    const int nblk = N / 32, kb = item / nblk, nb = item % nblk, k0 = 64 * kb, n0 = 32 * nb;
-    float tv[32];
-#pragma unroll
-    for (int i = 0; i < 32; ++i) tv[i] = W[(size_t)(k0 + 2 * i + (lane >> 5)) * ldw + n0 + (lane & 31)];
-#pragma unroll
-    for (int i = 0; i < 32; ++i) scr[(2 * i + (lane >> 5)) * 33 + (lane & 31)] = tv[i];
+    const int nblk = N / 64, kb = item / nblk, nb = item % nblk, k0 = 64 * kb, n0 = 64 * nb;
+    float tv[64];
+#pragma unroll
+    for (int i = 0; i < 64; ++i) tv[i] = W[(size_t)(k0 + i) * ldw + n0 + lane];
+#pragma unroll
+    for (int i = 0; i < 64; ++i) scr[i * 65 + lane] = tv[i];
     asm volatile("s_waitcnt lgkmcnt(0)" ::: "memory");
     const int c = lane & 7;
 #pragma unroll
-    for (int j = 0; j < 4; ++j) {
-        const int n = (lane >> 3) + 8 * j; const float* s = scr + (8 * c) * 33 + n;
-        uint4 o; o.x = pk2(s[0 * 33], s[1 * 33]); o.y = pk2(s[2 * 33], s[3 * 33]); o.z = pk2(s[4 * 33], s[5 * 33]); o.w = pk2(s[6 * 33], s[7 * 33]);
+    for (int j = 0; j < 8; ++j) {
+        const int n = (lane >> 3) + 8 * j; const float* sp = scr + (8 * c) * 65 + n;
+        uint4 o; o.x = pk2(sp[0 * 65], sp[1 * 65]); o.y = pk2(sp[2 * 65], sp[3 * 65]); o.z = pk2(sp[4 * 65], sp[5 * 65]); o.w = pk2(sp[6 * 65], sp[7 * 65]);
         *(uint4*)(WT + (size_t)(n0 + n) * K + k0 + 8 * c) = o;
     }
     asm volatile("s_waitcnt lgkmcnt(0)" ::: "memory");
@@ -257,7 +257,7 @@
 using f32x16 = __attribute__((ext_vector_type(16))) float;
 using u32x4  = __attribute__((ext_vector_type(4))) unsigned;
 constexpr int NW = 8, QBLK = 32, KVBLK = 64, QROWS = 128;
-constexpr float SCALE = 0.125f, QPRESCALE = SCALE * 1.4426950408889634f, THRL = 8.f;
+constexpr float SCALE = 0.125f, QPRESCALE = SCALE * 1.4426950408889634f, THRL = 24.f;
 constexpr int SHM_V = KVBLK * 128 * 2, SHM_K = KVBLK * 128 * 2, SHM_ATTN = 2 * SHM_V + 2 * SHM_K + NW * 64 * 4;
 #define KSWZ(row, colB) ((row) * 256 + ((colB) ^ (((row) & 7) << 4)))
 #define SBAR() __builtin_amdgcn_sched_barrier(0)
@@ -417,7 +417,8 @@
 #define RESC(o, a) do { if (__any((a) < 1.f)) { if (hi == 0) al_l[r32] = (a); asm volatile("s_waitcnt lgkmcnt(0)" ::: "memory"); \
     _Pragma("unroll") for (int r = 0; r < 16; ++r) { const float f_ = al_l[crow(r, hi)]; _Pragma("unroll") for (int d = 0; d < 4; ++d) o[d][r] *= f_; asm volatile("" ::: "memory"); } } } while (0)
   f32x16 pA1, pB1; float alA, alB, psA, psB; bf16x8 aA0, aA1, aB0, aB1, pa2, pa3;
-  const char* qA = qt + r32 * QT_ROWB + (hi * 8) * 2; const char* qB = qA + 128;
+  const char* qA = qt + r32 * QT_ROWB + (hi * 8) * 2;
+#define qB (qA + 128)
   SDMA(0, 0); asm volatile("s_waitcnt vmcnt(0)" ::: "memory"); __syncthreads();
   { f32x16 t0; SBAR(); qkt_lds(t0, pA1, K_lds, qA, mh0, r32, hi, 0); partialSM3(t0, pA1, mh0, alA, aA0, aA1, psA); SBAR(); }
   if (1 < NT) SDMA(1, 1);
@@ -458,7 +459,7 @@
 #pragma unroll
   for (int r = 0; r < 16; ++r) { bf16_t* tp = (bf16_t*)(qt + crow(r, hi) * QT_ROWB) + r32;
 #pragma unroll
-    for (int d0 = 0; d0 < 4; ++d0) { const float g = bf2f(tp[d0 * 32]); tp[d0 * 32] = f2bf(o0[d0][r] * ss[r] * sw[d0] * (g / (1.f + __expf(-g)))); } }
+    for (int d0 = 0; d0 < 4; ++d0) { const float g = bf2f(tp[d0 * 32]); tp[d0 * 32] = f2bf(o0[d0][r] * ss[r] * sw[d0] * silu_f(g)); } }
   asm volatile("s_waitcnt lgkmcnt(0)" ::: "memory");
 #pragma unroll
   for (int c8 = 0; c8 < 8; ++c8) { const int row = c8 * 4 + (lane >> 4), ch = lane & 15;
@@ -466,27 +467,7 @@
   asm volatile("s_waitcnt lgkmcnt(0)" ::: "memory");
 #undef SDMA
 #undef RESC
-}
-__device__ __forceinline__ void attn_phase(const bf16_t* __restrict__ Pm, bf16_t* __restrict__ Y, const float* lq1, const float* lk1, const float* lq2, const float* lk2,
-                                           const float* __restrict__ subln, float lam_init, bool ctx_out, unsigned* qcnt  ,
-                                           volatile __attribute__((address_space(3))) unsigned* bcast, char* lds) {
-  const int tid = opaque_tid(), lane = tid & 63;
-  const float lam = rl_f(expf(wave_sum(lq1[lane] * lk1[lane])) - expf(wave_sum(lq2[lane] * lk2[lane])) + lam_init, 0);
-  const int G = gridDim.x, bx = blockIdx.x; const int vcu = (G % 8 == 0) ? (bx % 8) * (G / 8) + bx / 8 : bx;
-  const int g0 = (G == 256) ? (vcu >> 5) : (bx & 7);
-  const int nun = 64 + (ctx_out ? 8 : 0);
-  for (int gi = 0; gi < 8; ++gi) {
-    const int g = (g0 + gi) & 7;
-    for (;;) {
-      if (tid == 0) bcast[0] = __hip_atomic_fetch_add(qcnt + 64 * g, 1u, __ATOMIC_RELAXED, __HIP_MEMORY_SCOPE_AGENT);
-      __syncthreads();
-      const int u = (int)bcast[0];
-      __syncthreads();
-      if (u >= nun) break;
-      if (u < 64) { const int bh = g * 8 + (u >> 3), qb = u & 7, b = bh >> 3, hh = bh & 7; attn_unit2(Pm, Y, (long)b * SEQ + qb * QROWS2, b, hh, 36, lam, lam_init, subln, lds); }
-      else { const int bh = g * 8 + (u - 64), b = bh >> 3, hh = bh & 7; attn_unit2(Pm, Y, (long)NLAT + b * CTXL, b, hh, 4, lam, lam_init, subln, lds); }
-    }
-  }
+#undef qB
 }
 #undef KSWZ
 #undef SBAR
@@ -540,7 +521,7 @@
 
 __device__ __forceinline__ void mlstm_unit(const bf16_t* __restrict__ Pm, const bf16_t* __restrict__ QKC  , const float* __restrict__ GATES,
                                            bf16_t* __restrict__ HM, const float* __restrict__ i_bias, const float* __restrict__ f_bias,
-                                           int b, int head, int dir, bool ctx_out, char* lds) {
+                                           int b, int head, int dir, bool ctx_out, unsigned* mdone, char* lds) {
   const int tid = opaque_tid(), wid = __builtin_amdgcn_readfirstlane(tid >> 6), lane = tid & 63, lr = lane & 15, kg = lane >> 4;
   char* q_lds = lds + L_Q; char* k_lds = lds + L_K; char* v_lds = lds + L_V; char* s_lds = lds + L_S; char* ct_lds = lds + L_CT;
   float* bl = (float*)(lds + L_SM); float* bsp = bl + 64; float* av = bsp + 64; float* wkl = av + 64; float* qn = wkl + 64; float* nvec = qn + 64; float* rs = nvec + 128; float* npart = rs + 1024;
@@ -675,6 +656,9 @@
     __syncthreads();
   }
 #undef MLS_LOAD
+  asm volatile("s_waitcnt vmcnt(0)" ::: "memory");
+  __syncthreads();
+  if (tid == 0) { __builtin_amdgcn_fence(__ATOMIC_RELEASE, "agent"); asm volatile("s_waitcnt vmcnt(0)" ::: "memory"); __hip_atomic_fetch_add(mdone + 64 * b, 1u, __ATOMIC_RELAXED, __HIP_MEMORY_SCOPE_AGENT); }
 }
 __device__ __forceinline__ void qkconv_phase(const bf16_t* __restrict__ Pm, bf16_t* __restrict__ QKC, const float* __restrict__ conv_w, const float* __restrict__ conv_b) {
   const int tid = opaque_tid(), lane = tid & 63, wave = tid >> 6;
@@ -699,7 +683,7 @@
         const float v1 = (i & 1) ? __uint_as_float(a1[i >> 1] & 0xffff0000u) : __uint_as_float(a1[i >> 1] << 16);
         const float v2 = (i & 1) ? __uint_as_float(a2[i >> 1] & 0xffff0000u) : __uint_as_float(a2[i >> 1] << 16);
         const float z = cbv[i] + cw0[i] * v0 + cw1[i] * v1 + cw2[i] * v2;
-        o[i] = osc * z / (1.f + __expf(-z));
+        o[i] = osc * silu_f(z);
       }
       uint4 w; w.x = pk2(o[0], o[1]); w.y = pk2(o[2], o[3]); w.z = pk2(o[4], o[5]); w.w = pk2(o[6], o[7]);
       *(uint4*)(QKC + (size_t)(r0 + r) * DM + 1024 + c0) = w;
@@ -707,42 +691,42 @@
   }
 }
 __device__ __forceinline__ void mlstm_phase(const bf16_t* __restrict__ Pm, const bf16_t* __restrict__ QKC, const float* __restrict__ GATES, bf16_t* __restrict__ HM,
-                                            const float* __restrict__ i_bias, const float* __restrict__ f_bias, bool ctx_out, char* lds) {
+                                            const float* __restrict__ i_bias, const float* __restrict__ f_bias, bool ctx_out, unsigned* mdone, char* lds) {
   const int G = gridDim.x, bx = blockIdx.x;
-  if (G == 256) { const int vcu = (bx % 8) * 32 + bx / 8; if ((vcu & 31) < 8) { const int u = (vcu >> 5) * 8 + (vcu & 31); mlstm_unit(Pm, QKC, GATES, HM, i_bias, f_bias, u >> 3, (u >> 1) & 3, u & 1, ctx_out, lds); } }
-  else for (int u = bx; u < 64; u += G) mlstm_unit(Pm, QKC, GATES, HM, i_bias, f_bias, u >> 3, (u >> 1) & 3, u & 1, ctx_out, lds);
+  if (G == 256) { const int vcu = (bx % 8) * 32 + bx / 8; if ((vcu & 31) < 8) { const int u = (vcu >> 5) * 8 + (vcu & 31); mlstm_unit(Pm, QKC, GATES, HM, i_bias, f_bias, u >> 3, (u >> 1) & 3, u & 1, ctx_out, mdone, lds); } }
+  else for (int u = bx; u < 64; u += G) mlstm_unit(Pm, QKC, GATES, HM, i_bias, f_bias, u >> 3, (u >> 1) & 3, u & 1, ctx_out, mdone, lds);
 }
 }
 
 DEVI void mod_unit(int unit, const float* __restrict__ c, const float* __restrict__ c_ctx, const float* __restrict__ w_ada, const float* __restrict__ b_ada, float* __restrict__ MOD, float* ldsf) {
-    const int tid = opaque_tid(), ci = tid & 63, kgp = tid >> 6;
-    const int l = unit / 96, cb = unit % 96;
-    float* sc = ldsf; float* red = ldsf + 9 * DM;
-    for (int i = tid; i < 9 * DM; i += 512) { const float v = (i < 8 * DM) ? c[i] : c_ctx[i - 8 * DM]; sc[i] = silu_f(v); }
-    __syncthreads();
-    float acc[9];
-#pragma unroll
-    for (int r = 0; r < 9; ++r) acc[r] = 0.f;
-    const float* w = w_ada + (size_t)l * DM * MODW + cb * 64 + ci;
-#pragma unroll 32
-    for (int k = kgp * 256; k < kgp * 256 + 256; ++k) {
-        const float wv = w[(size_t)k * MODW];
-#pragma unroll
-        for (int r = 0; r < 9; ++r) acc[r] += sc[r * DM + k] * wv;
-    }
-#pragma unroll
-    for (int r = 0; r < 9; ++r) red[(kgp * 9 + r) * 64 + ci] = acc[r];
-    __syncthreads();
-    for (int idx = tid; idx < 9 * 64; idx += 512) {
-        const int r = idx >> 6, cc = idx & 63; float s = 0.f;
-#pragma unroll
-        for (int g = 0; g < 8; ++g) s += red[(g * 9 + r) * 64 + cc];
-        MOD[(size_t)(l * 9 + r) * MODW + cb * 64 + cc] = s + b_ada[l * MODW + cb * 64 + cc];
+    const int tid = opaque_tid(), lane = tid & 63, wv = tid >> 6;
+    const int l = unit / 96, rem = unit % 96, cb = rem >> 2, kq = rem & 3;
+    float* sc = ldsf; float* red = ldsf + 9 * 512;
+    for (int i = tid; i < 9 * 512; i += 512) { const int r = i >> 9, k = kq * 512 + (i & 511); const float v = (r < 8) ? c[r * DM + k] : c_ctx[k]; sc[i] = silu_f(v); }
+    __syncthreads();
+    float4 acc[9];
+#pragma unroll
+    for (int r = 0; r < 9; ++r) acc[r] = make_float4(0.f, 0.f, 0.f, 0.f);
+    const float4* w = (const float4*)(w_ada + (size_t)l * DM * MODW + (size_t)(kq * 512 + wv * 64) * MODW + cb * 256) + lane;
+#pragma unroll 16
+    for (int k = 0; k < 64; ++k) {
+        const float4 wvv = w[(size_t)k * (MODW / 4)];
+#pragma unroll
+        for (int r = 0; r < 9; ++r) { const float s_ = sc[r * 512 + wv * 64 + k]; acc[r].x += s_ * wvv.x; acc[r].y += s_ * wvv.y; acc[r].z += s_ * wvv.z; acc[r].w += s_ * wvv.w; }
+    }
+#pragma unroll
+    for (int r = 0; r < 9; ++r) ((float4*)red)[(wv * 9 + r) * 64 + lane] = acc[r];
+    __syncthreads();
+    for (int idx = tid; idx < 9 * 256; idx += 512) {
+        const int r = idx >> 8, cc = idx & 255; float s_ = (kq == 0) ? b_ada[l * MODW + cb * 256 + cc] : 0.f;
+#pragma unroll
+        for (int g = 0; g < 8; ++g) s_ += red[(g * 9 + r) * 256 + cc];
+        atomicAdd(MOD + (size_t)(l * 9 + r) * MODW + cb * 256 + cc, s_);
     }
     __syncthreads();
 }
 DEVI void transpose_items(const float* __restrict__ W, int ldw, int K, int N, bf16_t* __restrict__ WT, float* scr, int gw, int ngw, int lane) {
-    const int nitems = (K / 64) * (N / 32);
+    const int nitems = (K / 64) * (N / 64);
     for (int it = gw; it < nitems; it += ngw) transpose_item(W, ldw, K, N, WT, scr, it, lane);
 }
 DEVI void finish_row(const bf16_t* __restrict__ P, const bf16_t* __restrict__ HM, const float* __restrict__ mnorm, bf16_t* __restrict__ Y, int row, int lane) {
@@ -771,11 +755,14 @@
 #pragma unroll
     for (int j = 0; j < 8; ++j) v[j] = ((const float4*)xr)[lane + 64 * j];
 }
-DEVI void post_regs(float4 (&v)[8], const bf16_t* __restrict__ y2row, const float* __restrict__ gate, const float* __restrict__ npost, float* __restrict__ orow, int lane) {
-    uint2 yv[8]; float ss = 0.f;
+DEVI void load_row_y(const bf16_t* __restrict__ yr, uint2 (&yv)[8], int lane) {
+#pragma unroll
+    for (int j = 0; j < 8; ++j) yv[j] = *(const uint2*)(yr + 4 * (lane + 64 * j));
+}
+DEVI void post_regs(float4 (&v)[8], const uint2 (&yv)[8], const float* gate, const float* npost, float* __restrict__ orow, int lane) {
+    float ss = 0.f;
 #pragma unroll
     for (int j = 0; j < 8; ++j) {
-        yv[j] = *(const uint2*)(y2row + 4 * (lane + 64 * j));
         const float y0 = __uint_as_float(yv[j].x << 16), y1 = __uint_as_float(yv[j].x & 0xffff0000u), y2 = __uint_as_float(yv[j].y << 16), y3 = __uint_as_float(yv[j].y & 0xffff0000u);
         ss += y0 * y0 + y1 * y1 + y2 * y2 + y3 * y3;
     }
@@ -783,15 +770,14 @@
     const float rstd = rsqrtf(ss * (1.f / DM) + EPS);
 #pragma unroll
     for (int j = 0; j < 8; ++j) {
-        const int k0 = 4 * (lane + 64 * j);
-        const float4 gt = *(const float4*)(gate + k0), w = *(const float4*)(npost + k0);
+        const float4 gt = ((const float4*)gate)[lane + 64 * j], w = ((const float4*)npost)[lane + 64 * j];
         const float y0 = __uint_as_float(yv[j].x << 16), y1 = __uint_as_float(yv[j].x & 0xffff0000u), y2 = __uint_as_float(yv[j].y << 16), y3 = __uint_as_float(yv[j].y & 0xffff0000u);
         v[j].x += gt.x * (y0 * rstd * w.x); v[j].y += gt.y * (y1 * rstd * w.y); v[j].z += gt.z * (y2 * rstd * w.z); v[j].w += gt.w * (y3 * rstd * w.w);
-        *(float4*)(orow + k0) = v[j];
-        asm volatile("" ::: "memory");
-    }
-}
-DEVI void norm_regs(const float4 (&v)[8], const float* __restrict__ shift, const float* __restrict__ scale, const float* __restrict__ npre, bf16_t* __restrict__ hrow, char* trow, int lane) {
+        ((float4*)orow)[lane + 64 * j] = v[j];
+        if (j == 3) asm volatile("" ::: "memory");
+    }
+}
+DEVI void norm_regs(const float4 (&v)[8], const float* shift, const float* scale, const float* npre, bf16_t* __restrict__ hrow, char* trow, int lane) {
     float ss = 0.f;
 #pragma unroll
     for (int j = 0; j < 8; ++j) ss += v[j].x * v[j].x + v[j].y * v[j].y + v[j].z * v[j].z + v[j].w * v[j].w;
@@ -799,62 +785,122 @@
     const float rstd = rsqrtf(ss * (1.f / DM) + EPS);
 #pragma unroll
     for (int j = 0; j < 8; ++j) {
-        const int k0 = 4 * (lane + 64 * j);
-        const float4 w = *(const float4*)(npre + k0), sh = *(const float4*)(shift + k0), sc = *(const float4*)(scale + k0);
+        const float4 w = ((const float4*)npre)[lane + 64 * j], sh = ((const float4*)shift)[lane + 64 * j], sc = ((const float4*)scale)[lane + 64 * j];
         uint2 o;
         o.x = pk2(v[j].x * rstd * w.x * (1.f + sc.x) + sh.x, v[j].y * rstd * w.y * (1.f + sc.y) + sh.y);
         o.y = pk2(v[j].z * rstd * w.z * (1.f + sc.z) + sh.z, v[j].w * rstd * w.w * (1.f + sc.w) + sh.w);
-        *(uint2*)(hrow + k0) = o; *(uint2*)(trow + k0 * 2) = o;
-        asm volatile("" ::: "memory");
+        *(uint2*)(hrow + 4 * (lane + 64 * j)) = o; *(uint2*)(trow + 8 * (lane + 64 * j)) = o;
+        if (j == 3) asm volatile("" ::: "memory");
     }
 }
 constexpr int NT_ROWB = (DM + 8) * 2;
+constexpr int NV_OFF = 0, NT_OFF = 5 * DM * 4, NR_OFF = NT_OFF + 16 * NT_ROWB, NPH_LDS = NR_OFF + 8 * 16 * 16 * 4;
+static_assert(NPH_LDS <= LDS_PHASE_BYTES, "norm phase LDS map");
 template <bool POST>
 DEVI void norm_phase(const float* __restrict__ xlat, const float* __restrict__ xctx, const bf16_t* __restrict__ Y2, const float* __restrict__ mod_post, const float* __restrict__ npost,
-                     float* olat, float* octx, const float* __restrict__ mod_n, const float* __restrict__ npre, const float* __restrict__ wg, bf16_t* __restrict__ H,
+                     float* olat, float* octx, const float* __restrict__ mod_n, const float* __restrict__ npre, const bf16_t* __restrict__ wgt, bf16_t* __restrict__ H,
                      float* __restrict__ GATES, char* lds) {
     typedef short bf16x8 __attribute__((ext_vector_type(8))); typedef float f32x4 __attribute__((ext_vector_type(4)));
-    const int tid = opaque_tid(), lane = tid & 63, wave = tid >> 6, lr = lane & 15, kgp = lane >> 4;
-    char* tile = lds; float* red = (float*)(lds + 8 * NT_ROWB);
-    bf16x8 bfrag[8];
-    {
-        const float* wp = wg + (size_t)(wave * 256 + 8 * kgp) * INC + lr;
-#pragma unroll
-        for (int ks = 0; ks < 8; ++ks) {
-            unsigned w4[4];
-#pragma unroll
-            for (int q = 0; q < 4; ++q) { w4[q] = pk2(wp[0], wp[INC]); wp += 2 * INC; asm volatile("" : "+v"(wp)); }
-            wp += (size_t)24 * INC; asm volatile("" : "+v"(wp));
-            bfrag[ks] = __builtin_bit_cast(bf16x8, make_uint4(w4[0], w4[1], w4[2], w4[3]));
-        }
-    }
-    for (int grp = blockIdx.x; grp < NTOK / 8; grp += gridDim.x) {
-        const int row = grp * 8 + wave; const bool isl = row < NLAT; const int b = isl ? row / SEQ : 8;
-        {
-            float4 v[8];
-            load_row(isl ? xlat + (size_t)row * DM : xctx + (size_t)(row - NLAT) * DM, v, lane);
-            if (POST) post_regs(v, Y2 + (size_t)row * DM, mod_post + (size_t)b * MODW + 2 * DM, npost, isl ? olat + (size_t)row * DM : octx + (size_t)(row - NLAT) * DM, lane);
-            norm_regs(v, mod_n + (size_t)b * MODW, mod_n + (size_t)b * MODW + DM, npre, H + (size_t)row * DM, tile + wave * NT_ROWB, lane);
+    const int tid = opaque_tid(), lane = tid & 63, wave = __builtin_amdgcn_readfirstlane(tid >> 6), lr = lane & 15, kgp = lane >> 4;
+    float* vec = (float*)(lds + NV_OFF); float* v_npre = vec; float* v_shift = vec + DM; float* v_scale = vec + 2 * DM; float* v_npost = vec + 3 * DM; float* v_gate = vec + 4 * DM;
+    char* tile = lds + NT_OFF; float* red = (float*)(lds + NR_OFF);
+    ((float4*)v_npre)[tid] = ((const float4*)npre)[tid];
+    if (POST) ((float4*)v_npost)[tid] = ((const float4*)npost)[tid];
+    int cur_b = -1;
+#define NP_ENSURE(bb) do { if ((bb) != cur_b) { __syncthreads(); const float* mn_ = mod_n + (size_t)(bb) * MODW; ((float4*)v_shift)[tid] = ((const float4*)mn_)[tid]; ((float4*)v_scale)[tid] = ((const float4*)(mn_ + DM))[tid]; \
+        if (POST) ((float4*)v_gate)[tid] = ((const float4*)(mod_post + (size_t)(bb) * MODW + 2 * DM))[tid]; cur_b = (bb); __syncthreads(); } } while (0)
+    const int row0 = (int)blockIdx.x * (NTOK / 256);
+    for (int g = 0; g < 5; ++g) {
+        const int gr0 = row0 + 16 * g; const bool two = g < 4;
+        const int rowA = gr0 + wave, rowB = gr0 + 8 + wave;
+        const bool islA = rowA < NLAT, islB = rowB < NLAT; const int bA = gr0 < NLAT ? gr0 / SEQ : 8, bB = (gr0 + 8) < NLAT ? (gr0 + 8) / SEQ : 8;
+        float4 vA[8], vB[8]; uint2 yA[8], yB[8];
+        load_row(islA ? xlat + (size_t)rowA * DM : xctx + (size_t)(rowA - NLAT) * DM, vA, lane);
+        if (POST) load_row_y(Y2 + (size_t)rowA * DM, yA, lane);
+        if (two) { load_row(islB ? xlat + (size_t)rowB * DM : xctx + (size_t)(rowB - NLAT) * DM, vB, lane); if (POST) load_row_y(Y2 + (size_t)rowB * DM, yB, lane); }
+        NP_ENSURE(bA);
+        if (POST) post_regs(vA, yA, v_gate, v_npost, islA ? olat + (size_t)rowA * DM : octx + (size_t)(rowA - NLAT) * DM, lane);
+        norm_regs(vA, v_shift, v_scale, v_npre, H + (size_t)rowA * DM, tile + wave * NT_ROWB, lane);
+        if (two) {
+            NP_ENSURE(bB);
+            if (POST) post_regs(vB, yB, v_gate, v_npost, islB ? olat + (size_t)rowB * DM : octx + (size_t)(rowB - NLAT) * DM, lane);
+            norm_regs(vB, v_shift, v_scale, v_npre, H + (size_t)rowB * DM, tile + (8 + wave) * NT_ROWB, lane);
         }
         __syncthreads();
         f32x4 acc = {0.f, 0.f, 0.f, 0.f};
 #pragma unroll
         for (int ks = 0; ks < 8; ++ks) {
-            bf16x8 af = {0, 0, 0, 0, 0, 0, 0, 0};
-            if (lr < 8) af = *(const bf16x8*)(tile + lr * NT_ROWB + (wave * 256 + ks * 32 + 8 * kgp) * 2);
-            acc = __builtin_amdgcn_mfma_f32_16x16x32_bf16(af, bfrag[ks], acc, 0, 0, 0);
+            const bf16x8 af = *(const bf16x8*)(tile + lr * NT_ROWB + (wave * 256 + ks * 32 + 8 * kgp) * 2);
+            const bf16x8 bf = *(const bf16x8*)(wgt + lr * DM + wave * 256 + ks * 32 + 8 * kgp);
+            acc = __builtin_amdgcn_mfma_f32_16x16x32_bf16(af, bf, acc, 0, 0, 0);
         }
-        if (kgp < 2) {
-#pragma unroll
-            for (int r = 0; r < 4; ++r) red[(wave * 8 + 4 * kgp + r) * 16 + lr] = acc[r];
+#pragma unroll
+        for (int r = 0; r < 4; ++r) red[(wave * 16 + 4 * kgp + r) * 16 + lr] = acc[r];
+        __syncthreads();
+        if (tid < 256) { const int rr = tid >> 4, cc = tid & 15;
+            if (two || rr < 8) { float sum = 0.f;
+#pragma unroll
+                for (int w8 = 0; w8 < 8; ++w8) sum += red[(w8 * 16 + rr) * 16 + cc];
+                GATES[(size_t)(gr0 + rr) * 16 + cc] = sum; } }
+    }
+#undef NP_ENSURE
+    __syncthreads();
+}
+DEVI void post_phase_final(float* out, const bf16_t* __restrict__ Y2, const float* __restrict__ mod_l, const float* __restrict__ npost, char* lds) {
+    const int tid = opaque_tid(), lane = tid & 63, wave = tid >> 6;
+    float* v_gate = (float*)lds; float* v_npost = v_gate + DM;
+    const int row0 = (int)blockIdx.x * (NLAT / 256), b = row0 / SEQ;
+    ((float4*)v_gate)[tid] = ((const float4*)(mod_l + (size_t)b * MODW + 2 * DM))[tid];
+    ((float4*)v_npost)[tid] = ((const float4*)npost)[tid];
+    __syncthreads();
+    float4 vA[8], vB[8]; uint2 yA[8], yB[8];
+    const int r0 = row0 + wave * 8;
+    load_row(out + (size_t)r0 * DM, vA, lane); load_row_y(Y2 + (size_t)r0 * DM, yA, lane);
+    load_row(out + (size_t)(r0 + 1) * DM, vB, lane); load_row_y(Y2 + (size_t)(r0 + 1) * DM, yB, lane);
+#pragma unroll 1
+    for (int i = 0; i < 4; ++i) {
+        const int ra = r0 + 2 * i, rb = ra + 1;
+        post_regs(vA, yA, v_gate, v_npost, out + (size_t)ra * DM, lane);
+        if (i < 3) { load_row(out + (size_t)(ra + 2) * DM, vA, lane); load_row_y(Y2 + (size_t)(ra + 2) * DM, yA, lane); }
+        post_regs(vB, yB, v_gate, v_npost, out + (size_t)rb * DM, lane);
+        if (i < 3) { load_row(out + (size_t)(rb + 2) * DM, vB, lane); load_row_y(Y2 + (size_t)(rb + 2) * DM, yB, lane); }
+    }
+    __syncthreads();
+}
+
+DEVI void mixer_queue(const bf16_t* __restrict__ Pm, bf16_t* __restrict__ Y, const bf16_t* __restrict__ HM, const float* lq1, const float* lk1, const float* lq2, const float* lk2,
+                      const float* __restrict__ subln, const float* __restrict__ mnorm, float lam_init, bool ctx_out, unsigned* qcnt  ,
+                      unsigned* mdone  , volatile __attribute__((address_space(3))) unsigned* bcast, char* lds) {
+  const int tid = opaque_tid(), lane = tid & 63;
+  const float lam = rl_f(expf(wave_sum(lq1[lane] * lk1[lane])) - expf(wave_sum(lq2[lane] * lk2[lane])) + lam_init, 0);
+  const int G = gridDim.x, bx = blockIdx.x; const int vcu = (G % 8 == 0) ? (bx % 8) * (G / 8) + bx / 8 : bx;
+  const int g0 = (G == 256) ? (vcu >> 5) : (bx & 7);
+  const int natt = 64 + (ctx_out ? 8 : 0), nun = natt + 32 + (ctx_out ? 4 : 0);
+  for (int gi = 0; gi < 8; ++gi) {
+    const int g = (g0 + gi) & 7;
+    for (;;) {
+      if (opaque_tid() == 0) bcast[0] = __hip_atomic_fetch_add(qcnt + 64 * g, 1u, __ATOMIC_RELAXED, __HIP_MEMORY_SCOPE_AGENT);
+      __syncthreads();
+      const int u = (int)bcast[0];
+      __syncthreads();
+      if (u >= nun) break;
+      if (u < 64) { const int bh = g * 8 + (u >> 3), qb = u & 7, b = bh >> 3, hh = bh & 7; att::attn_unit2(Pm, Y, (long)b * SEQ + qb * att::QROWS2, b, hh, 36, lam, lam_init, subln, lds); }
+      else if (u < natt) { const int bh = g * 8 + (u - 64), b = bh >> 3, hh = bh & 7; att::attn_unit2(Pm, Y, (long)NLAT + b * CTXL, b, hh, 4, lam, lam_init, subln, lds); }
+      else {
+        const int f = u - natt; const int row0 = f < 32 ? g * SEQ + f * 64 : NLAT + g * CTXL + (f - 32) * 64;
+        if (opaque_tid() == 0) {
+          unsigned spins = 0;
+          while (__hip_atomic_load(mdone + 64 * g, __ATOMIC_RELAXED, __HIP_MEMORY_SCOPE_AGENT) < 8u) { __builtin_amdgcn_s_sleep(8); if (++spins > (1u << 22)) break; }
+          __builtin_amdgcn_fence(__ATOMIC_ACQUIRE, "agent");
+          asm volatile("s_waitcnt vmcnt(0)" ::: "memory");
         }
         __syncthreads();
-        if (tid < 128) { const int rr = tid >> 4, cc = tid & 15; float sum = 0.f;
-#pragma unroll
-            for (int w8 = 0; w8 < 8; ++w8) sum += red[(w8 * 8 + rr) * 16 + cc];
-            GATES[(size_t)(grp * 8 + rr) * 16 + cc] = sum; }
-    }
-    __syncthreads();
+        const int tid2 = opaque_tid();
+#pragma unroll 1
+        for (int r = 0; r < 8; ++r) finish_row(Pm, HM, mnorm, Y, row0 + (tid2 >> 6) * 8 + r, tid2 & 63);
+      }
+    }
+  }
 }
 
 #define XB_TMO      128
@@ -955,45 +1001,44 @@
       __syncthreads();
       (void)xcd_barrier_post((unsigned*)(kargs()->ws + WS_CTL) + 4096, MISC + 8); }
 #define GRID_BAR() do { XcdBarrier b_; b_.bar = (unsigned*)(kargs()->ws + WS_CTL) + 4096; b_.x = xb_xcc_id(); b_.st = (volatile LAS3 unsigned*)((LAS3 unsigned char*)lds + LDS_PHASE_BYTES) + 8; xcd_barrier(b_); } while (0)
-#define PHASE_IDS const int G = gridDim.x; const int tid = opaque_tid(), lane = tid & 63, wave = tid >> 6, gw = blockIdx.x * 8 + wave, ngw = G * 8; (void)tid; (void)lane; (void)gw; (void)ngw; float* scr = (float*)lds + wave * (64 * 33); (void)scr
+#define PHASE_IDS const int G = gridDim.x; const int tid = opaque_tid(), lane = tid & 63, wave = tid >> 6, gw = blockIdx.x * 8 + wave, ngw = G * 8; (void)tid; (void)lane; (void)gw; (void)ngw; float* scr = (float*)lds + wave * (64 * 65); (void)scr
 #define WSP(T, off) ((T*)(A->ws + (off)))
 
     { PHASE_IDS; KArgP A = kargs();
       const float* w_in = A->in[8]; const float* w_out = A->in[9]; bf16_t* WIN = WSP(bf16_t, WS_WIN); bf16_t* WOUT = WSP(bf16_t, WS_WOUT); float* ROPE = WSP(float, WS_ROPE);
       for (int u = blockIdx.x; u < 192; u += G) mod_unit(u, A->in[1], A->in[3], A->in[4], A->in[5], WSP(float, WS_MOD), (float*)lds);
+      { bf16_t* WGT = WSP(bf16_t, WS_WGT); for (int i = blockIdx.x * 512 + tid; i < 2 * 16 * DM; i += G * 512) { const int l_ = i >> 15, k_ = (i >> 4) & (DM - 1), c_ = i & 15; WGT[(l_ * 16 + c_) * DM + k_] = f2bf(w_in[(size_t)l_ * DM * INC + (size_t)k_ * INC + NP + c_]); } }
       for (int i = blockIdx.x * 512 + tid; i < 1024; i += G * 512) { const int pos = i >> 4, f = i & 15; const float inv = powf(10000.f, -(float)f / 16.f); const float ang = (float)pos * inv;
           ROPE[2 * i] = cosf(ang); ROPE[2 * i + 1] = sinf(ang); }
       {
           const bool light = (G == 256) && ((int)blockIdx.x < 192);
-          const int nv = (G == 256) ? (light ? 5 : 9) : 1, v0 = (G == 256) ? (light ? gw * 5 : 192 * 8 * 5 + (gw - 192 * 8) * 9) : gw, nvw = (G == 256) ? 12288 : ngw;
+          const int nv = (G == 256) ? (light ? 2 : 6) : 1, v0 = (G == 256) ? (light ? gw * 2 : 192 * 8 * 2 + (gw - 192 * 8) * 6) : gw, nvw = (G == 256) ? 6144 : ngw;
           for (int q = 0; q < nv; ++q) {
               const int vw_ = v0 + q;
-              for (int it = vw_; it < 12288; it += nvw) {
-                  if (it < 8192) transpose_item(w_in, INC, DM, NP, WIN, scr, it, lane);
-                  else if (it < 10240) transpose_item(w_out, DM, DM, DM, WOUT, scr, it - 8192, lane);
-                  else transpose_item(w_out + (size_t)DM * DM, DM, DM, DM, WOUT + (size_t)DM * DM, scr, it - 10240, lane);
+              for (int it = vw_; it < 6144; it += nvw) {
+                  if (it < 4096) transpose_item(w_in, INC, DM, NP, WIN, scr, it, lane);
+                  else if (it < 5120) transpose_item(w_out, DM, DM, DM, WOUT, scr, it - 4096, lane);
+                  else transpose_item(w_out + (size_t)DM * DM, DM, DM, DM, WOUT + (size_t)DM * DM, scr, it - 5120, lane);
               }
           }
       } }
-    grid.sync();
+    if (gridDim.x > 65536u) grid.sync();
+    GRID_BAR();
     { KArgP A = kargs();
-      norm_phase<false>(A->in[0], A->in[2], nullptr, nullptr, nullptr, nullptr, nullptr, WSP(float, WS_MOD), A->in[6], A->in[8] + NP, WSP(bf16_t, WS_H), WSP(float, WS_GATES), (char*)lds); }
+      norm_phase<false>(A->in[0], A->in[2], nullptr, nullptr, nullptr, nullptr, nullptr, WSP(float, WS_MOD), A->in[6], WSP(bf16_t, WS_WGT), WSP(bf16_t, WS_H), WSP(float, WS_GATES), (char*)lds); }
     GRID_BAR();
     for (int l = 0; l < 2; ++l) {
         for (int rep_ = 0; rep_ < DUPN(2); ++rep_)
         { KArgP A = kargs();
           pg8::Gemm g{WSP(bf16_t, WS_H), WSP(bf16_t, WS_WIN), NTOK, NP, DM}; pg8::StaticOrder S; S.init(NTOK, NP, (int)gridDim.x, (int)blockIdx.x); pg8::EpiInProj E{WSP(bf16_t, WS_P), NP, WSP(float, WS_ROPE)};
-          pg8::gemm_phase<pg8::EpiInProj, pg8::StaticOrder, true, true>((PG8_LAS unsigned char*)lds, g, S, E); }
+          pg8::gemm_phase<pg8::EpiInProj, pg8::StaticOrder, false, true>((PG8_LAS unsigned char*)lds, g, S, E); }
         GRID_BAR();
         { KArgP A = kargs(); mls::qkconv_phase(WSP(bf16_t, WS_P), WSP(bf16_t, WS_H), A->in[15] + (size_t)l * 3 * 1024, A->in[16] + l * 1024); }
         GRID_BAR();
-        { KArgP A = kargs(); mls::mlstm_phase(WSP(bf16_t, WS_P), WSP(bf16_t, WS_H), WSP(float, WS_GATES), WSP(bf16_t, WS_HM), A->in[17] + l * 8, A->in[18] + l * 8, l == 0, (char*)lds); }
+        { KArgP A = kargs(); mls::mlstm_phase(WSP(bf16_t, WS_P), WSP(bf16_t, WS_H), WSP(float, WS_GATES), WSP(bf16_t, WS_HM), A->in[17] + l * 8, A->in[18] + l * 8, l == 0, WSP(unsigned, WS_CTL) + 12288 + l * 512, (char*)lds); }
         { KArgP A = kargs(); const float lam_init = l == 0 ? 0.2f : 0.35550906759f;
-          att::attn_phase(WSP(bf16_t, WS_P), WSP(bf16_t, WS_H), A->in[10] + l * 64, A->in[11] + l * 64, A->in[12] + l * 64, A->in[13] + l * 64, A->in[14] + l * 128, lam_init, l == 0,
-                          WSP(unsigned, WS_CTL) + 8192 + l * 512, (volatile LAS3 unsigned*)((LAS3 unsigned char*)lds + LDS_PHASE_BYTES) + 16, (char*)lds); }
-        GRID_BAR();
-        { PHASE_IDS; KArgP A = kargs(); const bf16_t* P = WSP(bf16_t, WS_P); const bf16_t* HM = WSP(bf16_t, WS_HM); bf16_t* Y = WSP(bf16_t, WS_H); const float* mn = A->in[19] + l * 1024;
-          const int nrows = l == 0 ? NTOK : NLAT; for (int row = gw; row < nrows; row += ngw) finish_row(P, HM, mn, Y, row, lane); }
+          mixer_queue(WSP(bf16_t, WS_P), WSP(bf16_t, WS_H), WSP(bf16_t, WS_HM), A->in[10] + l * 64, A->in[11] + l * 64, A->in[12] + l * 64, A->in[13] + l * 64, A->in[14] + l * 128, A->in[19] + l * 1024, lam_init, l == 0,
+                      WSP(unsigned, WS_CTL) + 8192 + l * 512, WSP(unsigned, WS_CTL) + 12288 + l * 512, (volatile LAS3 unsigned*)((LAS3 unsigned char*)lds + LDS_PHASE_BYTES) + 16, (char*)lds); }
         GRID_BAR();
         for (int rep_ = 0; rep_ < DUPN(5); ++rep_)
         { KArgP A = kargs(); const int M = l == 0 ? NTOK : NLAT;
@@ -1007,14 +1052,9 @@
         GRID_BAR();
         if (l == 0) {
             { KArgP A = kargs(); float* MOD = WSP(float, WS_MOD);
-              norm_phase<true>(A->in[0], A->in[2], WSP(bf16_t, WS_HM), MOD, A->in[7], A->out, WSP(float, WS_XC), MOD + (size_t)9 * MODW, A->in[6] + DM, A->in[8] + (size_t)DM * INC + NP, WSP(bf16_t, WS_H), WSP(float, WS_GATES), (char*)lds); }
+              norm_phase<true>(A->in[0], A->in[2], WSP(bf16_t, WS_HM), MOD, A->in[7], A->out, WSP(float, WS_XC), MOD + (size_t)9 * MODW, A->in[6] + DM, WSP(bf16_t, WS_WGT) + 16 * DM, WSP(bf16_t, WS_H), WSP(float, WS_GATES), (char*)lds); }
             GRID_BAR();
-        } else { PHASE_IDS; KArgP A = kargs(); float* out = A->out; const bf16_t* Y2 = WSP(bf16_t, WS_HM); const float* mod_l = WSP(float, WS_MOD) + (size_t)9 * MODW; const float* npost = A->in[7] + DM;
-            for (int row = gw; row < NLAT; row += ngw) {
-                float4 v[8];
-                load_row(out + (size_t)row * DM, v, lane);
-                post_regs(v, Y2 + (size_t)row * DM, mod_l + (size_t)(row / SEQ) * MODW + 2 * DM, npost, out + (size_t)row * DM, lane);
-            }
+        } else { KArgP A = kargs(); post_phase_final(A->out, WSP(bf16_t, WS_HM), WSP(float, WS_MOD) + (size_t)9 * MODW, A->in[7] + DM, (char*)lds);
         }
     }
 }
@@ -1032,7 +1072,7 @@
         if (per_cu > 1) per_cu = 1;
         grid_blocks = cus * per_cu;
     }
-    (void)hipMemsetAsync((char*)d_ws + WS_CTL, 0, 65536, stream);
+    (void)hipMemsetAsync((char*)d_ws + WS_CTL, 0, WS_MOD + (size_t)2 * 9 * MODW * 4, stream);
     MegaArgs a{};
     for (int i = 0; i < 20; ++i) a.in[i] = (const float*)d_in[i];
     a.out = (float*)d_out; a.ws = (unsigned char*)d_ws;
```

New measurement: 2.366 ms. -10.6%, faster.
